# Kernel tuning notes

Measured on AMD Instinct MI355X. Metric: run time of the kernel, lower is better.

The kernel has to match this reference:

```python
"""One inference step of a 1-layer hybrid streaming encoder (parallel head groups, Hymba style).

Each layer is a single mixer sub-layer. The pre-RMSNormed input goes through ONE combined input
projection whose columns are split among three head groups. Their gated outputs are concatenated
into ONE output projection and added to the residual stream.
  A: DSA-style sparse attention (8 heads x 64). A lightweight indexer (8 heads x 32, one shared
     key of width 32, per-query head weights) scores keys; each query keeps
     k = min(256, L/4) admissible keys and gathers them. T5 relative bias, QK-norm.
  B: differential attention (4 heads; two q/k maps of width 32 each, value width 64) with a
     learned lambda, per-head sub-RMSNorm and a (1 - lambda_init) factor. T5 bias, QK-norm.
  C: cross-attention into 256 memory tokens (4 heads x 64). QK-norm, no positional bias.
Every branch output is multiplied by SiLU(gate) taken from the same input projection.
Chunk-causal masking uses CHUNK = 64.

Inputs:
  x_prompt   (BATCH, SEQ, D_MODEL)
  x_sample   (DEC_BATCH, DEC_SEQ, D_MODEL)
  mem_prompt (BATCH, 256, D_MODEL)
  cache_a_k, cache_a_v (DEPTH, DEC_BATCH, PAST_LEN, 8, 64)
  cache_a_kidx         (DEPTH, DEC_BATCH, PAST_LEN, 32)
  cache_b_k            (DEPTH, DEC_BATCH, PAST_LEN, 4, 2, 32)
  cache_b_v            (DEPTH, DEC_BATCH, PAST_LEN, 4, 64)
  cache_mem_k, cache_mem_v (DEPTH, DEC_BATCH, 256, 4, 64)
  followed by the weights.

Output tuple:
  (y_prompt (BATCH,SEQ,D),
   y_sample (DEC_BATCH,DEC_SEQ,D),
   p_a_k, p_a_v (DEPTH,BATCH,SEQ,8,64),
   p_a_kidx (DEPTH,BATCH,SEQ,32),
   p_b_k (DEPTH,BATCH,SEQ,4,2,32),
   p_b_v (DEPTH,BATCH,SEQ,4,64),
   p_mem_k, p_mem_v (DEPTH,BATCH,256,4,64),
   s_a_k, s_a_v (DEPTH,DEC_BATCH,DEC_SEQ,8,64),
   s_a_kidx (DEPTH,DEC_BATCH,DEC_SEQ,32),
   s_b_k (DEPTH,DEC_BATCH,DEC_SEQ,4,2,32),
   s_b_v (DEPTH,DEC_BATCH,DEC_SEQ,4,64))
"""
import math
import jax, jax.numpy as jnp
from jax import lax
import numpy as np

D_MODEL = 1024
BATCH = 1
SEQ = 16384
DEPTH = 1
DEC_BATCH = 32
DEC_SEQ = 64
PAST_LEN = 1024

CHUNK = 64
Q_BLOCK = 128
D_A = 64
H_A = D_MODEL // 128
H_I = 8
D_I = 32
TOPK_MAX = 256
H_B = D_MODEL // 256
D_BQK = 32
D_BV = 64
H_C = D_MODEL // 256
D_C = 64
N_MEM = 256
N_BUCKETS = 32
MAX_DIST = 128
EPS = 1e-6
NEG = -1e30
W_A = H_A * D_A
W_B = H_B * D_BV
W_C = H_C * D_C
D_MIX = W_A + W_B + W_C
SPLIT_SIZES = (W_A, W_A, W_A, W_A, H_I * D_I, D_I, H_I,
               H_B * 2 * D_BQK, H_B * 2 * D_BQK, W_B, W_B, W_C, W_C)
SPLIT_POINTS = tuple(int(v) for v in np.cumsum(SPLIT_SIZES)[:-1])
D_IN = int(sum(SPLIT_SIZES))


def rmsnorm(x, g):
    xf = x.astype(jnp.float32)
    y = xf * lax.rsqrt(jnp.mean(xf * xf, axis=-1, keepdims=True) + EPS)
    return (y * g.astype(jnp.float32)).astype(x.dtype)


def rel_bucket(rel):
    nb = N_BUCKETS // 2
    ret = jnp.where(rel > 0, nb, 0)
    n = jnp.abs(rel)
    max_exact = nb // 2
    nf = jnp.maximum(n, 1).astype(jnp.float32)
    large = max_exact + (jnp.log(nf / max_exact) / math.log(MAX_DIST / max_exact)
                         * (nb - max_exact)).astype(jnp.int32)
    large = jnp.minimum(large, nb - 1)
    return ret + jnp.where(n < max_exact, n, large)


def qkv_proj(x, ln_g, w_in, a_qn, a_kn, b_qn, b_kn, c_qn):
    bn, t, _ = x.shape
    h = rmsnorm(x, ln_g)
    aq, ak, av, ag, iq, ik, iw, bq, bk, bv, bg, cq, cg = jnp.split(h @ w_in, SPLIT_POINTS, axis=-1)
    aq = rmsnorm(aq.reshape(bn, t, H_A, D_A), a_qn)
    ak = rmsnorm(ak.reshape(bn, t, H_A, D_A), a_kn)
    av = av.reshape(bn, t, H_A, D_A)
    iq = iq.reshape(bn, t, H_I, D_I)
    bq = rmsnorm(bq.reshape(bn, t, H_B, 2, D_BQK), b_qn)
    bk = rmsnorm(bk.reshape(bn, t, H_B, 2, D_BQK), b_kn)
    bv = bv.reshape(bn, t, H_B, D_BV)
    cq = rmsnorm(cq.reshape(bn, t, H_C, D_C), c_qn)
    return aq, ak, av, ag, iq, ik, iw, bq, bk, bv, bg, cq, cg


def mem_kv(mem, mem_ln, w_mem_kv, c_kn):
    bn, m, _ = mem.shape
    mk, mv = jnp.split(rmsnorm(mem, mem_ln) @ w_mem_kv, 2, axis=-1)
    return rmsnorm(mk.reshape(bn, m, H_C, D_C), c_kn), mv.reshape(bn, m, H_C, D_C)


def dsa_attend(aq, iq, iw, ak, av, ik, q_pos, k_pos, tab, topk):
    tq = q_pos.shape[0]
    adm = (k_pos[None, :] // CHUNK) <= (q_pos[:, None] // CHUNK)
    dots = jnp.einsum('bthd,bsd->bths', iq, ik)
    score = jnp.einsum('bth,bths->bts', iw, jax.nn.relu(dots)).astype(jnp.float32)
    score = jnp.where(adm[None], score, NEG)
    _, idx = lax.top_k(score, topk)
    valid = adm[jnp.arange(tq)[None, :, None], idx]
    k_sel = jax.vmap(lambda kb, ib: kb[ib])(ak, idx)
    v_sel = jax.vmap(lambda vb, ib: vb[ib])(av, idx)
    logits = jnp.einsum('bthd,btkhd->bthk', aq, k_sel).astype(jnp.float32) * (D_A ** -0.5)
    rel = k_pos[idx] - q_pos[None, :, None]
    logits = logits + jnp.swapaxes(tab[rel_bucket(rel)], -1, -2).astype(jnp.float32)
    logits = jnp.where(valid[:, :, None, :], logits, NEG)
    p = jax.nn.softmax(logits, axis=-1).astype(av.dtype)
    return jnp.einsum('bthk,btkhd->bthd', p, v_sel)


def diff_attend(bq, bk, bv, q_pos, k_pos, tab, lam, lam_init, subln_g):
    s = jnp.einsum('bthcd,bshcd->bchts', bq, bk).astype(jnp.float32) * (D_BQK ** -0.5)
    rel = k_pos[None, :] - q_pos[:, None]
    bias = jnp.transpose(tab[rel_bucket(rel)], (2, 0, 1)).astype(jnp.float32)
    adm = (k_pos[None, :] // CHUNK) <= (q_pos[:, None] // CHUNK)
    p = jax.nn.softmax(jnp.where(adm, s + bias, NEG), axis=-1)
    attn = p[:, 0] - lam * p[:, 1]
    o = jnp.einsum('bhts,bshd->bthd', attn.astype(bv.dtype), bv)
    return rmsnorm(o, subln_g) * (1.0 - lam_init)


def mem_attend(cq, mk, mv):
    s = jnp.einsum('bthd,bmhd->bhtm', cq, mk).astype(jnp.float32) * (D_C ** -0.5)
    p = jax.nn.softmax(s, axis=-1).astype(mv.dtype)
    return jnp.einsum('bhtm,bmhd->bthd', p, mv)


def diff_lambda(lq1, lk1, lq2, lk2, lam_init):
    f32 = jnp.float32
    return (jnp.exp(jnp.sum(lq1.astype(f32) * lk1.astype(f32)))
            - jnp.exp(jnp.sum(lq2.astype(f32) * lk2.astype(f32))) + lam_init)


def merge(x, oa, ob, oc, ag, bg, cg, w_out):
    bn, t, _ = x.shape
    o = jnp.concatenate([oa.reshape(bn, t, W_A) * jax.nn.silu(ag),
                         ob.reshape(bn, t, W_B) * jax.nn.silu(bg),
                         oc.reshape(bn, t, W_C) * jax.nn.silu(cg)], axis=-1)
    return x + o @ w_out


def setup_inputs(seed: int = 0) -> dict:
    key = jax.random.key(seed)
    ks = jax.random.split(key, 32)
    f32 = jnp.float32

    def nrm(k, shape, s=1.0):
        return jax.random.normal(k, shape, f32) * s

    def gain(k, shape):
        return 1.0 + 0.02 * jax.random.normal(k, shape, f32)

    return {
        "x_prompt": nrm(ks[0], (BATCH, SEQ, D_MODEL)),
        "x_sample": nrm(ks[1], (DEC_BATCH, DEC_SEQ, D_MODEL)),
        "mem_prompt": nrm(ks[2], (BATCH, N_MEM, D_MODEL)),
        "cache_a_k": nrm(ks[3], (DEPTH, DEC_BATCH, PAST_LEN, H_A, D_A)),
        "cache_a_v": nrm(ks[4], (DEPTH, DEC_BATCH, PAST_LEN, H_A, D_A)),
        "cache_a_kidx": nrm(ks[5], (DEPTH, DEC_BATCH, PAST_LEN, D_I)),
        "cache_b_k": nrm(ks[6], (DEPTH, DEC_BATCH, PAST_LEN, H_B, 2, D_BQK)),
        "cache_b_v": nrm(ks[7], (DEPTH, DEC_BATCH, PAST_LEN, H_B, D_BV)),
        "cache_mem_k": nrm(ks[8], (DEPTH, DEC_BATCH, N_MEM, H_C, D_C)),
        "cache_mem_v": nrm(ks[9], (DEPTH, DEC_BATCH, N_MEM, H_C, D_C)),
        "rel_table": nrm(ks[10], (N_BUCKETS, H_A + H_B), 0.5),
        "ln_g": gain(ks[11], (DEPTH, D_MODEL)),
        "w_in": nrm(ks[12], (DEPTH, D_MODEL, D_IN), D_MODEL ** -0.5),
        "w_out": nrm(ks[13], (DEPTH, D_MIX, D_MODEL), D_MIX ** -0.5),
        "a_qn": gain(ks[14], (DEPTH, D_A)),
        "a_kn": gain(ks[15], (DEPTH, D_A)),
        "b_qn": gain(ks[16], (DEPTH, D_BQK)),
        "b_kn": gain(ks[17], (DEPTH, D_BQK)),
        "b_subln": gain(ks[18], (DEPTH, D_BV)),
        "lam_q1": nrm(ks[19], (DEPTH, D_BQK), 0.1),
        "lam_k1": nrm(ks[20], (DEPTH, D_BQK), 0.1),
        "lam_q2": nrm(ks[21], (DEPTH, D_BQK), 0.1),
        "lam_k2": nrm(ks[22], (DEPTH, D_BQK), 0.1),
        "c_qn": gain(ks[23], (DEPTH, D_C)),
        "c_kn": gain(ks[24], (DEPTH, D_C)),
        "mem_ln": gain(ks[25], (DEPTH, D_MODEL)),
        "w_mem_kv": nrm(ks[26], (DEPTH, D_MODEL, 2 * W_C), D_MODEL ** -0.5),
    }


def reference(x_prompt, x_sample, mem_prompt, cache_a_k, cache_a_v, cache_a_kidx, cache_b_k,
              cache_b_v, cache_mem_k, cache_mem_v, rel_table, ln_g, w_in, w_out, a_qn, a_kn,
              b_qn, b_kn, b_subln, lam_q1, lam_k1, lam_q2, lam_k2, c_qn, c_kn, mem_ln, w_mem_kv):
    tab_a = rel_table[:, :H_A]
    tab_b = rel_table[:, H_A:]

    t_p = x_prompt.shape[1]
    pos_p = jnp.arange(t_p, dtype=jnp.int32)
    topk_p = min(TOPK_MAX, t_p // 4)
    n_blk = t_p // Q_BLOCK

    def to_blocks(t):
        return jnp.moveaxis(t.reshape((t.shape[0], n_blk, Q_BLOCK) + t.shape[2:]), 1, 0)

    def from_blocks(t):
        t = jnp.moveaxis(t, 0, 1)
        return t.reshape((t.shape[0], t_p) + t.shape[3:])

    p_ak, p_av, p_aki, p_bk, p_bv, p_mk, p_mv = [], [], [], [], [], [], []
    h = x_prompt
    for l in range(DEPTH):
        lam_init = 0.8 - 0.6 * math.exp(-0.3 * l)
        lam = diff_lambda(lam_q1[l], lam_k1[l], lam_q2[l], lam_k2[l], lam_init)
        aq, ak, av, ag, iq, ik, iw, bq, bk, bv, bg, cq, cg = qkv_proj(
            h, ln_g[l], w_in[l], a_qn[l], a_kn[l], b_qn[l], b_kn[l], c_qn[l])
        mk, mv = mem_kv(mem_prompt, mem_ln[l], w_mem_kv[l], c_kn[l])
        sub_g = b_subln[l]

        def block_step(args):
            aq_b, iq_b, iw_b, bq_b, qp = args
            oa_b = dsa_attend(aq_b, iq_b, iw_b, ak, av, ik, qp, pos_p, tab_a, topk_p)
            ob_b = diff_attend(bq_b, bk, bv, qp, pos_p, tab_b, lam, lam_init, sub_g)
            return oa_b, ob_b

        oa, ob = lax.map(block_step, (to_blocks(aq), to_blocks(iq), to_blocks(iw), to_blocks(bq),
                                      pos_p.reshape(n_blk, Q_BLOCK)))
        oc = mem_attend(cq, mk, mv)
        h = merge(h, from_blocks(oa), from_blocks(ob), oc, ag, bg, cg, w_out[l])
        p_ak.append(ak); p_av.append(av); p_aki.append(ik)
        p_bk.append(bk); p_bv.append(bv); p_mk.append(mk); p_mv.append(mv)
    y_prompt = h

    t_s = x_sample.shape[1]
    past = cache_a_k.shape[2]
    l_tot = past + t_s
    q_pos_s = past + jnp.arange(t_s, dtype=jnp.int32)
    k_pos_s = jnp.arange(l_tot, dtype=jnp.int32)
    topk_s = min(TOPK_MAX, l_tot // 4)

    s_ak, s_av, s_aki, s_bk, s_bv = [], [], [], [], []
    g = x_sample
    for l in range(DEPTH):
        lam_init = 0.8 - 0.6 * math.exp(-0.3 * l)
        lam = diff_lambda(lam_q1[l], lam_k1[l], lam_q2[l], lam_k2[l], lam_init)
        aq, ak, av, ag, iq, ik, iw, bq, bk, bv, bg, cq, cg = qkv_proj(
            g, ln_g[l], w_in[l], a_qn[l], a_kn[l], b_qn[l], b_kn[l], c_qn[l])
        akf = jnp.concatenate([cache_a_k[l], ak], axis=1)
        avf = jnp.concatenate([cache_a_v[l], av], axis=1)
        ikf = jnp.concatenate([cache_a_kidx[l], ik], axis=1)
        bkf = jnp.concatenate([cache_b_k[l], bk], axis=1)
        bvf = jnp.concatenate([cache_b_v[l], bv], axis=1)

        def dsa_one(args):
            q1, i1, w1, k1, v1, ik1 = args
            return dsa_attend(q1[None], i1[None], w1[None], k1[None], v1[None], ik1[None],
                              q_pos_s, k_pos_s, tab_a, topk_s)[0]

        oa = lax.map(dsa_one, (aq, iq, iw, akf, avf, ikf))
        ob = diff_attend(bq, bkf, bvf, q_pos_s, k_pos_s, tab_b, lam, lam_init, b_subln[l])
        oc = mem_attend(cq, cache_mem_k[l], cache_mem_v[l])
        g = merge(g, oa, ob, oc, ag, bg, cg, w_out[l])
        s_ak.append(ak); s_av.append(av); s_aki.append(ik); s_bk.append(bk); s_bv.append(bv)
    y_sample = g

    p_a_k = jnp.stack(p_ak); p_a_v = jnp.stack(p_av); p_a_kidx = jnp.stack(p_aki)
    p_b_k = jnp.stack(p_bk); p_b_v = jnp.stack(p_bv)
    p_mem_k = jnp.stack(p_mk); p_mem_v = jnp.stack(p_mv)
    s_a_k = jnp.stack(s_ak); s_a_v = jnp.stack(s_av); s_a_kidx = jnp.stack(s_aki)
    s_b_k = jnp.stack(s_bk); s_b_v = jnp.stack(s_bv)
    return (y_prompt, y_sample, p_a_k, p_a_v, p_a_kidx, p_b_k, p_b_v, p_mem_k, p_mem_v,
            s_a_k, s_a_v, s_a_kidx, s_b_k, s_b_v)
```

## Files before the change

kernel.hip:

```cpp
#include <hip/hip_runtime.h>
#include <hip/hip_cooperative_groups.h>
#include <cstdio>
#include <cstdint>
namespace cg = cooperative_groups;

#define NT 256

constexpr int D = 1024, SEQ = 16384, DECB = 32, DECS = 64, PAST = 1024, NMEM = 256;
constexpr int MROWS = SEQ + DECB * DECS;
constexpr int DIN = 3880;
constexpr int LDP = 264;
constexpr int PC_IQ = 0, PC_IW = 256;
constexpr float EPS = 1e-6f;

constexpr size_t O_YP = 0, O_YS = 16777216, O_PAK = 18874368, O_PAV = 27262976, O_PAKI = 35651584, O_PBK = 36175872,
                 O_PBV = 40370176, O_PMK = 44564480, O_PMV = 44630016, O_SAK = 44695552, O_SAV = 45744128,
                 O_SAKI = 46792704, O_SBK = 46858240, O_SBV = 47382528;

typedef _Float16 h16;
typedef h16 h16x2 __attribute__((ext_vector_type(2)));
typedef h16 h16x4 __attribute__((ext_vector_type(4)));
typedef h16 h16x8 __attribute__((ext_vector_type(8)));
typedef float f32x4 __attribute__((ext_vector_type(4)));
typedef unsigned u32x4 __attribute__((ext_vector_type(4)));
typedef __bf16 bf16x8 __attribute__((ext_vector_type(8)));
typedef __bf16 bf16x2 __attribute__((ext_vector_type(2)));
typedef float f32x2 __attribute__((ext_vector_type(2)));
__device__ __forceinline__ unsigned pkbf(float a, float b) { const f32x2 v = {a, b}; return __builtin_bit_cast(unsigned, __builtin_convertvector(v, bf16x2)); }
typedef float f32x16 __attribute__((ext_vector_type(16)));

constexpr int NPAD_IN = 3968;
constexpr float LOG2E = 1.4426950408889634f;
constexpr size_t WS_XH = 0;
constexpr size_t WS_O16 = WS_XH;
constexpr size_t WS_HMH = WS_XH + (size_t)MROWS * D * 2;
constexpr size_t WS_WTIN = WS_HMH + (size_t)NMEM * D * 2;
constexpr size_t WS_WTOUT = WS_WTIN + (size_t)NPAD_IN * D * 2;
constexpr size_t WS_WTMEM = WS_WTOUT + (size_t)D * D * 2;
constexpr size_t WS_QA = WS_WTMEM + (size_t)512 * D * 2;
constexpr size_t WS_QB = WS_QA + (size_t)MROWS * 512 * 2;
constexpr size_t WS_QC = WS_QB + (size_t)MROWS * 256 * 2;
constexpr size_t WS_G = WS_QC + (size_t)MROWS * 256 * 2;
constexpr size_t WS_KB_P = WS_G + (size_t)MROWS * 1024 * 2;
constexpr size_t WS_VTB_P = WS_KB_P + (size_t)SEQ * 256 * 2;
constexpr size_t WS_MK_P = WS_VTB_P + (size_t)SEQ * 256 * 2;
constexpr size_t WS_MVT_P = WS_MK_P + (size_t)NMEM * 256 * 2;
constexpr size_t WS_KA_P = WS_MVT_P + (size_t)NMEM * 256 * 2;
constexpr size_t WS_VTA_P = WS_KA_P + (size_t)SEQ * 512 * 2;
constexpr size_t WS_MASK_P = WS_VTA_P + (size_t)SEQ * 512 * 2;
constexpr size_t WS_MASK_S = WS_MASK_P + (size_t)SEQ * 512 * 4;
constexpr size_t WS_IQ16 = WS_MASK_S + (size_t)DECB * DECS * 34 * 4;
constexpr size_t WS_IK_P = WS_IQ16 + (size_t)MROWS * 256 * 2;
constexpr size_t WS_IK_S = WS_IK_P + (size_t)SEQ * 32 * 2;
constexpr size_t WS_CTL = WS_IK_S + (size_t)DECB * (PAST + DECS) * 32 * 2;
constexpr int REDO_LD = 64;
constexpr size_t WS_REDO = WS_CTL + 256;
constexpr size_t WS_P = WS_REDO + (size_t)2048 * REDO_LD * 4;
constexpr size_t WS_END = WS_P + (size_t)MROWS * LDP * 4;

struct Params {
    const float* in[27];
    float* out;
    unsigned char* ws;
    int ph_lo, ph_hi;
};

__device__ __forceinline__ float wave_sum(float v) {
#pragma unroll
    for (int o = 1; o < 64; o <<= 1) v += __shfl_xor(v, o);
    return v;
}
__device__ __forceinline__ float wave_max(float v) {
#pragma unroll
    for (int o = 1; o < 64; o <<= 1) v = fmaxf(v, __shfl_xor(v, o));
    return v;
}
__device__ __forceinline__ float silu(float x) { return x / (1.0f + expf(-x)); }

__device__ __forceinline__ int rel_bucket(int rel) {
    const int ret = rel > 0 ? 16 : 0;
    const int n = rel < 0 ? -rel : rel;
    int b;
    if (n < 8) b = n;
    else if (n < 12) b = 8;
    else if (n < 16) b = 9;
    else if (n < 23) b = 10;
    else if (n < 32) b = 11;
    else if (n < 46) b = 12;
    else if (n < 64) b = 13;
    else if (n < 91) b = 14;
    else b = 15;
    return ret + b;
}

__device__ __forceinline__ void rms_row_h(const float* x, const float* g, h16* o, int lane) {
    const float4* xr = (const float4*)x;
    const float4* gr = (const float4*)g;
    float4 v[4];
    float s = 0.f;
#pragma unroll
    for (int j = 0; j < 4; ++j) { v[j] = xr[lane + 64 * j]; s += v[j].x * v[j].x + v[j].y * v[j].y + v[j].z * v[j].z + v[j].w * v[j].w; }
    s = wave_sum(s);
    const float r = 1.0f / sqrtf(s * (1.0f / 1024.0f) + EPS);
#pragma unroll
    for (int j = 0; j < 4; ++j) {
        const float4 gg = gr[lane + 64 * j];
        h16x4 o4; o4.x = (h16)(v[j].x * r * gg.x); o4.y = (h16)(v[j].y * r * gg.y); o4.z = (h16)(v[j].z * r * gg.z); o4.w = (h16)(v[j].w * r * gg.w);
        ((h16x4*)o)[lane + 64 * j] = o4;
    }
}

__device__ __forceinline__ void transpose_item(const float* __restrict__ W, int ldw, int c0, int nvalid, int k0, h16* __restrict__ WT, int r0, float* scr, int lane) {
#pragma unroll 8
    for (int i = 0; i < 32; ++i) {
        const int kk = 2 * i + (lane >> 5), n = lane & 31;
        scr[kk * 33 + n] = (n < nvalid) ? W[(size_t)(k0 + kk) * ldw + c0 + n] : 0.f;
    }
    asm volatile("s_waitcnt lgkmcnt(0)" ::: "memory");
    const int c = lane & 7;
#pragma unroll
    for (int j = 0; j < 4; ++j) {
        const int n = (lane >> 3) + 8 * j;
        const float* s = scr + (8 * c) * 33 + n;
        h16x8 o;
#pragma unroll
        for (int e = 0; e < 8; ++e) o[e] = (h16)s[e * 33];
        *(h16x8*)(WT + (size_t)(r0 + n) * 1024 + k0 + 8 * c) = o;
    }
    asm volatile("s_waitcnt lgkmcnt(0)" ::: "memory");
}

__device__ __forceinline__ int inproj_col(int np) { return np < 2304 ? np : (np < 3840 ? np + 40 : np - 3840 + 2304); }

__device__ void phase0(const Params& p, unsigned char* smem) {
    int tid0 = threadIdx.x; asm volatile("" : "+v"(tid0));
    const int lane = tid0 & 63, w = tid0 >> 6;
    const int gw = blockIdx.x * 4 + w, ngw = gridDim.x * 4;
    h16* XH = (h16*)(p.ws + WS_XH);
    h16* HMH = (h16*)(p.ws + WS_HMH);
    h16* WTIN = (h16*)(p.ws + WS_WTIN);
    h16* WTOUT = (h16*)(p.ws + WS_WTOUT);
    h16* WTMEM = (h16*)(p.ws + WS_WTMEM);
    float* scr = (float*)smem + w * (64 * 33);
    constexpr int N_ROWS = MROWS + NMEM;
    constexpr int I_IN = 16 * (NPAD_IN / 32), I_OUT = 16 * 32, I_MEM = 16 * 16, I_KIDX = DECB * (PAST / 64);
    for (int it = gw; it < N_ROWS + I_IN + I_OUT + I_MEM + I_KIDX; it += ngw) {
        if (it < N_ROWS) {
            const int r = it;
            if (r < SEQ) rms_row_h(p.in[0] + (size_t)r * D, p.in[11], XH + (size_t)r * D, lane);
            else if (r < MROWS) rms_row_h(p.in[1] + (size_t)(r - SEQ) * D, p.in[11], XH + (size_t)r * D, lane);
            else rms_row_h(p.in[2] + (size_t)(r - MROWS) * D, p.in[25], HMH + (size_t)(r - MROWS) * D, lane);
        } else if (it < N_ROWS + I_IN) {
            const int r = it - N_ROWS, nb = r % (NPAD_IN / 32), kb = r / (NPAD_IN / 32);
            const int np0 = nb * 32;
            int nvalid = DIN - np0; nvalid = nvalid < 0 ? 0 : (nvalid > 32 ? 32 : nvalid);
            const int c0 = nvalid > 0 ? inproj_col(np0) : 0;
            transpose_item(p.in[12], DIN, c0, nvalid, kb * 64, WTIN, np0, scr, lane);
        } else if (it < N_ROWS + I_IN + I_OUT) {
            const int r = it - N_ROWS - I_IN, nb = r % 32, kb = r / 32;
            transpose_item(p.in[13], D, nb * 32, 32, kb * 64, WTOUT, nb * 32, scr, lane);
        } else if (it < N_ROWS + I_IN + I_OUT + I_MEM) {
            const int r = it - N_ROWS - I_IN - I_OUT, nb = r % 16, kb = r / 16;
            transpose_item(p.in[26], 512, nb * 32, 32, kb * 64, WTMEM, nb * 32, scr, lane);
        } else {
            const int r = it - N_ROWS - I_IN - I_OUT - I_MEM, b = r / (PAST / 64), key = (r % (PAST / 64)) * 64 + lane;
            const f32x4* src = (const f32x4*)(p.in[5] + ((size_t)b * PAST + key) * 32);
            h16* dst = (h16*)(p.ws + WS_IK_S) + ((size_t)b * (PAST + DECS) + key) * 32;
            float ss = 0.f;
#pragma unroll
            for (int c = 0; c < 4; ++c) {
                const f32x4 x0 = src[2 * c], x1 = src[2 * c + 1];
                h16x8 o;
#pragma unroll
                for (int e = 0; e < 4; ++e) { o[e] = (h16)x0[e]; o[4 + e] = (h16)x1[e]; ss = fmaf(x0[e], x0[e], ss); ss = fmaf(x1[e], x1[e], ss); }
                *(h16x8*)(dst + 8 * c) = o;
            }
            ss = wave_max(ss);
            if (lane == 0) atomicMax((unsigned*)(p.ws + WS_CTL) + 1 + b, __float_as_uint(ss));
        }
    }
}

constexpr int CS_LD = 132;
template <class Epi>
__device__ __forceinline__ void gemm_tile(const Params& p, const h16* __restrict__ A, const h16* __restrict__ Bt, int m0, int n0, unsigned char* smem, const Epi& epi) {
    int tid = threadIdx.x; asm volatile("" : "+v"(tid));
    const int lane = tid & 63, wid = tid >> 6, wm = wid >> 1, wn = wid & 1;
    const int l31 = lane & 31, hh = lane >> 5;
    f32x16 acc[2][2];
#pragma unroll
    for (int a = 0; a < 2; ++a)
#pragma unroll
        for (int b = 0; b < 2; ++b)
#pragma unroll
            for (int r = 0; r < 16; ++r) acc[a][b][r] = 0.f;
    const unsigned char* agl[4]; const unsigned char* bgl[4]; int ldo[4];
#pragma unroll
    for (int i = 0; i < 4; ++i) {
        const int row = 32 * wid + 8 * i + (lane >> 3), slot = lane & 7, ch = slot ^ ((row >> 1) & 7);
        agl[i] = (const unsigned char*)(A + (size_t)(m0 + row) * 1024 + ch * 8);
        bgl[i] = (const unsigned char*)(Bt + (size_t)(n0 + row) * 1024 + ch * 8);
        ldo[i] = (32 * wid + 8 * i) * 128;
    }
#define GT_DMA(stage_, kt_) do { const int ko_ = ((kt_) < 15 ? (kt_) : 15) * 128; \
        _Pragma("unroll") for (int i = 0; i < 4; ++i) { \
            __builtin_amdgcn_global_load_lds((const unsigned*)(agl[i] + ko_), (__attribute__((address_space(3))) unsigned*)(smem + (stage_) * 32768 + ldo[i]), 16, 0, 0); \
            __builtin_amdgcn_global_load_lds((const unsigned*)(bgl[i] + ko_), (__attribute__((address_space(3))) unsigned*)(smem + (stage_) * 32768 + 16384 + ldo[i]), 16, 0, 0); } } while (0)
    const int sw = (l31 >> 1) & 7;
    const int arow = (wm * 64 + l31) * 128, brow = (wn * 64 + l31) * 128;
    __syncthreads();
    GT_DMA(0, 0);
    __syncthreads();
    for (int kt = 0; kt < 16; ++kt) {
        const unsigned char* As = smem + (kt & 1) * 32768; const unsigned char* Bs = As + 16384;
        GT_DMA((kt + 1) & 1, kt + 1);
#pragma unroll
        for (int s = 0; s < 4; ++s) {
            const int co = (((2 * s + hh) ^ sw) << 4);
            h16x8 a[2], b[2];
#pragma unroll
            for (int mt = 0; mt < 2; ++mt) a[mt] = *(const h16x8*)(As + arow + mt * 32 * 128 + co);
#pragma unroll
            for (int nt = 0; nt < 2; ++nt) b[nt] = *(const h16x8*)(Bs + brow + nt * 32 * 128 + co);
#pragma unroll
            for (int mt = 0; mt < 2; ++mt)
#pragma unroll
                for (int nt = 0; nt < 2; ++nt) acc[mt][nt] = __builtin_amdgcn_mfma_f32_32x32x16_f16(a[mt], b[nt], acc[mt][nt], 0, 0, 0);
        }
        __syncthreads();
    }
#undef GT_DMA
    float* Cs = (float*)smem;
#pragma unroll
    for (int mt = 0; mt < 2; ++mt)
#pragma unroll
        for (int nt = 0; nt < 2; ++nt)
#pragma unroll
            for (int r = 0; r < 16; ++r) {
                const int row = wm * 64 + mt * 32 + (r & 3) + 8 * (r >> 2) + 4 * hh, col = wn * 64 + nt * 32 + l31;
                Cs[row * CS_LD + col] = acc[mt][nt][r];
            }
    __syncthreads();
    epi(p, Cs, m0, n0, tid);
}

__device__ __forceinline__ float group_sum16(float v) { v += __shfl_xor(v, 1); v += __shfl_xor(v, 2); v += __shfl_xor(v, 4); v += __shfl_xor(v, 8); return v; }
__device__ __forceinline__ float group_sum8(float v) { v += __shfl_xor(v, 1); v += __shfl_xor(v, 2); v += __shfl_xor(v, 4); return v; }

struct Seg {
    float* bp; float* bs; int ld; int col; int norm; const float* gain;
    h16* hp; h16* hs; int hld; int hcol; float hscale;
    int vt; int head;
};

__device__ __forceinline__ Seg seg_of(const Params& p, int n0) {
    float* P = (float*)(p.ws + WS_P);
    float* out = p.out;
    h16* QA = (h16*)(p.ws + WS_QA); h16* QB = (h16*)(p.ws + WS_QB); h16* QC = (h16*)(p.ws + WS_QC); h16* G = (h16*)(p.ws + WS_G);
    Seg s; s.norm = 0; s.gain = nullptr; s.hp = nullptr; s.hs = nullptr; s.hld = 0; s.hcol = 0; s.hscale = 1.f; s.vt = 0; s.head = 0;
    s.bp = nullptr; s.bs = nullptr; s.ld = 0; s.col = 0;
#define SEG_O(op, os, ldv, c) do { s.bp = out + (op); s.bs = out + (os) - (size_t)SEQ * (ldv); s.ld = (ldv); s.col = (c); } while (0)
#define SEG_H(ptr, ldv, c, sc) do { s.hp = (ptr); s.hs = (ptr); s.hld = (ldv); s.hcol = (c); s.hscale = (sc); } while (0)
    if (n0 < 512) { s.norm = 64; s.gain = p.in[14]; SEG_H(QA, 512, n0, 0.125f * LOG2E); }
    else if (n0 < 1024) { SEG_O(O_PAK, O_SAK, 512, n0 - 512); s.norm = 64; s.gain = p.in[15]; s.hp = (h16*)(p.ws + WS_KA_P); s.hs = nullptr; s.hld = 512; s.hcol = n0 - 512; }
    else if (n0 < 1536) { SEG_O(O_PAV, O_SAV, 512, n0 - 1024); s.vt = 1; s.head = (n0 - 1024) >> 6; }
    else if (n0 < 2048) { SEG_H(G, 1024, n0 - 1536, 1.f); }
    else if (n0 < 2304) { s.bp = P; s.bs = P; s.ld = LDP; s.col = PC_IQ + n0 - 2048; SEG_H((h16*)(p.ws + WS_IQ16), 256, n0 - 2048, 1.f); }
    else if (n0 < 2560) { s.norm = 32; s.gain = p.in[16]; SEG_H(QB, 256, n0 - 2304, 0.17677669529663687f * LOG2E); }
    else if (n0 < 2816) { SEG_O(O_PBK, O_SBK, 256, n0 - 2560); s.norm = 32; s.gain = p.in[17]; s.hp = (h16*)(p.ws + WS_KB_P); s.hs = nullptr; s.hld = 256; s.hcol = n0 - 2560; }
    else if (n0 < 3072) { SEG_O(O_PBV, O_SBV, 256, n0 - 2816); s.vt = 2; s.head = (n0 - 2816) >> 6; }
    else if (n0 < 3328) { SEG_H(G, 1024, 512 + n0 - 3072, 1.f); }
    else if (n0 < 3584) { s.norm = 64; s.gain = p.in[23]; SEG_H(QC, 256, n0 - 3328, 0.125f * LOG2E); }
    else { SEG_H(G, 1024, 768 + n0 - 3584, 1.f); }
#undef SEG_O
#undef SEG_H
    return s;
}

__device__ __forceinline__ void vt_store(const float* Cs, int j, h16* dst_base, size_t ldv, int tid) {
    const int dv = tid & 63, rq = tid >> 6;
    h16* dst = dst_base + (size_t)dv * ldv + 32 * rq;
#pragma unroll
    for (int e8 = 0; e8 < 4; ++e8) {
        u32x4 o;
#pragma unroll
        for (int e = 0; e < 4; ++e) o[e] = pkbf(Cs[(32 * rq + 8 * e8 + 2 * e) * CS_LD + 64 * j + dv], Cs[(32 * rq + 8 * e8 + 2 * e + 1) * CS_LD + 64 * j + dv]);
        *(u32x4*)(dst + 8 * e8) = o;
    }
}

struct EpiIn {
    __device__ __forceinline__ void operator()(const Params& p, const float* Cs, int m0, int n0, int tid) const {
        const int cg = tid & 15, r0 = tid >> 4;
#pragma unroll 1
        for (int j = 0; j < 2; ++j) {
            const int n0j = n0 + 64 * j;
            if (n0j >= DIN) continue;
            if (n0j == 3840) {
                float* P = (float*)(p.ws + WS_P);
                float mx0 = 0.f, mx1 = 0.f;
#pragma unroll 1
                for (int i = 0; i < 8; ++i) {
                    const int rl = r0 + 16 * i, row = m0 + rl;
                    const float4 v = *(const float4*)&Cs[rl * CS_LD + 4 * cg];
                    float ss = (cg < 8) ? (v.x * v.x + v.y * v.y + v.z * v.z + v.w * v.w) : 0.f;
                    ss = group_sum8(ss);
                    if (i < 4) mx0 = fmaxf(mx0, ss); else mx1 = fmaxf(mx1, ss);
                    if (cg < 8) {
                        float* dst = (row < SEQ ? p.out + O_PAKI + (size_t)row * 32 : p.out + O_SAKI + (size_t)(row - SEQ) * 32) + 4 * cg; *(float4*)dst = v;
                        h16x4 hv; hv.x = (h16)v.x; hv.y = (h16)v.y; hv.z = (h16)v.z; hv.w = (h16)v.w;
                        h16* hd = row < SEQ ? (h16*)(p.ws + WS_IK_P) + (size_t)row * 32 : (h16*)(p.ws + WS_IK_S) + ((size_t)((row - SEQ) >> 6) * (PAST + DECS) + PAST + ((row - SEQ) & 63)) * 32;
                        *(h16x4*)(hd + 4 * cg) = hv;
                    }
                    else if (cg < 10) { *(float4*)(P + (size_t)row * LDP + PC_IW + 4 * (cg - 8)) = v; }
                }
                if (cg == 0) {
                    unsigned* ctl = (unsigned*)(p.ws + WS_CTL);
                    if (m0 < SEQ) atomicMax(ctl, __float_as_uint(fmaxf(mx0, mx1)));
                    else { const int b0 = (m0 - SEQ) >> 6; atomicMax(ctl + 1 + b0, __float_as_uint(mx0)); atomicMax(ctl + 2 + b0, __float_as_uint(mx1)); }
                }
                continue;
            }
            const Seg s = seg_of(p, n0j);
            float4 g4 = make_float4(1.f, 1.f, 1.f, 1.f);
            if (s.norm == 64) g4 = *(const float4*)(s.gain + 4 * cg);
            else if (s.norm == 32) g4 = *(const float4*)(s.gain + ((4 * cg) & 31));
#pragma unroll 1
            for (int i = 0; i < 8; ++i) {
                const int rl = r0 + 16 * i, row = m0 + rl;
                float4 v = *(const float4*)&Cs[rl * CS_LD + 64 * j + 4 * cg];
                if (s.norm) {
                    float ss = v.x * v.x + v.y * v.y + v.z * v.z + v.w * v.w;
                    float sc;
                    if (s.norm == 64) { ss = group_sum16(ss); sc = 1.0f / sqrtf(ss * (1.0f / 64.0f) + EPS); }
                    else { ss = group_sum8(ss); sc = 1.0f / sqrtf(ss * (1.0f / 32.0f) + EPS); }
                    v.x *= sc * g4.x; v.y *= sc * g4.y; v.z *= sc * g4.z; v.w *= sc * g4.w;
                }
                if (s.bp) *(float4*)((row < SEQ ? s.bp : s.bs) + (size_t)row * s.ld + s.col + 4 * cg) = v;
                h16* hb = row < SEQ ? s.hp : s.hs;
                if (hb) {
                    h16x4 hv; hv.x = (h16)(v.x * s.hscale); hv.y = (h16)(v.y * s.hscale); hv.z = (h16)(v.z * s.hscale); hv.w = (h16)(v.w * s.hscale);
                    *(h16x4*)(hb + (size_t)row * s.hld + s.hcol + 4 * cg) = hv;
                }
            }
            if (s.vt == 2 && m0 < SEQ) vt_store(Cs, j, (h16*)(p.ws + WS_VTB_P) + (size_t)(s.head * 64) * SEQ + m0, SEQ, tid);
            if (s.vt == 1 && m0 < SEQ) vt_store(Cs, j, (h16*)(p.ws + WS_VTA_P) + (size_t)(s.head * 64) * SEQ + m0, SEQ, tid);
        }
    }
};

struct EpiMem {
    __device__ __forceinline__ void operator()(const Params& p, const float* Cs, int m0, int n0, int tid) const {
        const int cg = tid & 15, r0 = tid >> 4;
#pragma unroll 1
        for (int j = 0; j < 2; ++j) {
            const int n0j = n0 + 64 * j;
            const bool isk = n0j < 256;
            const float4 g4 = isk ? *(const float4*)(p.in[24] + 4 * cg) : make_float4(1.f, 1.f, 1.f, 1.f);
#pragma unroll 1
            for (int i = 0; i < 8; ++i) {
                const int rl = r0 + 16 * i, row = m0 + rl;
                float4 v = *(const float4*)&Cs[rl * CS_LD + 64 * j + 4 * cg];
                if (isk) {
                    float ss = group_sum16(v.x * v.x + v.y * v.y + v.z * v.z + v.w * v.w);
                    const float sc = 1.0f / sqrtf(ss * (1.0f / 64.0f) + EPS);
                    v.x *= sc * g4.x; v.y *= sc * g4.y; v.z *= sc * g4.z; v.w *= sc * g4.w;
                    h16x4 hv; hv.x = (h16)v.x; hv.y = (h16)v.y; hv.z = (h16)v.z; hv.w = (h16)v.w;
                    *(h16x4*)((h16*)(p.ws + WS_MK_P) + (size_t)row * 256 + n0j + 4 * cg) = hv;
                }
                float* dst = p.out + (isk ? O_PMK : O_PMV) + (size_t)row * 256 + (isk ? n0j : n0j - 256) + 4 * cg;
                *(float4*)dst = v;
            }
            if (!isk) vt_store(Cs, j, (h16*)(p.ws + WS_MVT_P) + (size_t)(((n0j - 256) >> 6) * 64) * NMEM + m0, NMEM, tid);
        }
    }
};

struct EpiOut {
    __device__ __forceinline__ void operator()(const Params& p, const float* Cs, int m0, int n0, int tid) const {
        const int cg = tid & 15, r0 = tid >> 4;
#pragma unroll 1
        for (int i = 0; i < 8; ++i) {
            const int rl = r0 + 16 * i, row = m0 + rl;
            const float* x = (row < SEQ ? p.in[0] + (size_t)row * D : p.in[1] + (size_t)(row - SEQ) * D) + n0 + 4 * cg;
            float* y = (row < SEQ ? p.out + O_YP + (size_t)row * D : p.out + O_YS + (size_t)(row - SEQ) * D) + n0 + 4 * cg;
#pragma unroll
            for (int j = 0; j < 2; ++j) {
                const float4 v = *(const float4*)&Cs[rl * CS_LD + 64 * j + 4 * cg];
                const float4 xv = *(const float4*)(x + 64 * j);
                *(float4*)(y + 64 * j) = make_float4(xv.x + v.x, xv.y + v.y, xv.z + v.z, xv.w + v.w);
            }
        }
    }
};

__device__ void phase1(const Params& p, unsigned char* smem) {
    const h16* XH = (const h16*)(p.ws + WS_XH);
    const h16* HMH = (const h16*)(p.ws + WS_HMH);
    const h16* WTIN = (const h16*)(p.ws + WS_WTIN);
    const h16* WTMEM = (const h16*)(p.ws + WS_WTMEM);
    const EpiIn ein{}; const EpiMem emem{};
    const int G = gridDim.x;
    if ((G & 7) == 0) {
        const int xcd = blockIdx.x & 7, local = blockIdx.x >> 3, LG = G >> 3;
        for (int lin = local; lin < 6 * 96; lin += LG) {
            const int rgroup = lin / 96, rem = lin % 96, chalf = rem / 48, rem2 = rem % 48, r = rem2 >> 4, c = chalf * 16 + (rem2 & 15);
            if (c >= 31) continue;
            const int rt = xcd + 8 * (rgroup * 3 + r);
            gemm_tile(p, XH, WTIN, rt * 128, c * 128, smem, ein);
        }
        if (blockIdx.x < 8) { const int rt = blockIdx.x / 4, ct = blockIdx.x % 4; gemm_tile(p, HMH, WTMEM, rt * 128, ct * 128, smem, emem); }
    } else {
        constexpr int NCT = NPAD_IN / 128, NRT = MROWS / 128;
        constexpr int N_IN = NCT * NRT, N_MEM = 2 * 4;
        for (int it = blockIdx.x; it < N_IN + N_MEM; it += gridDim.x) {
            if (it < N_IN) { const int rt = it / NCT, ct = it % NCT; gemm_tile(p, XH, WTIN, rt * 128, ct * 128, smem, ein); }
            else { const int im = it - N_IN, rt = im / 4, ct = im % 4; gemm_tile(p, HMH, WTMEM, rt * 128, ct * 128, smem, emem); }
        }
    }
}

struct KeySrc {
    const float* cache; const float* fresh; int past; int ld;
    __device__ __forceinline__ const float* row(int k) const { return k < past ? cache + (size_t)k * ld : fresh + (size_t)(k - past) * ld; }
};

__device__ __forceinline__ unsigned fkey(float f) { const unsigned u = __float_as_uint(f); return (u & 0x80000000u) ? ~u : (u | 0x80000000u); }

struct SmemDsa {
    float sc[16384];
    float iq[256]; float iw[8];
    unsigned hist[256]; unsigned mw[512];
    int wcnt[4]; int wcnt2[4]; int misc[4];
};

__device__ void select_item(const Params& p, unsigned char* smem, int item) {
    SmemDsa& S = *(SmemDsa*)smem;
    int tid = threadIdx.x; asm volatile("" : "+v"(tid));
    const int lane = tid & 63, w = tid >> 6;
    const float* P = (const float*)(p.ws + WS_P);
    int row, N, mst; KeySrc ki; unsigned* mout;
    if (item < SEQ) {
        row = item; N = 64 * (item / 64 + 1);
        ki = KeySrc{nullptr, p.out + O_PAKI, 0, 32};
        mout = (unsigned*)(p.ws + WS_MASK_P) + item; mst = SEQ;
    } else {
        const int bt = item - SEQ, b = bt / DECS;
        row = item; N = PAST + DECS;
        ki = KeySrc{p.in[5] + (size_t)b * PAST * 32, p.out + O_SAKI + (size_t)b * DECS * 32, PAST, 32};
        mout = (unsigned*)(p.ws + WS_MASK_S) + (size_t)bt * 34; mst = 1;
    }
    const int nw = N / 32;
    __syncthreads();
    if (N <= 256) {
        if (tid < nw) mout[(size_t)tid * mst] = 0xffffffffu;
        return;
    }
    S.iq[tid] = P[(size_t)row * LDP + PC_IQ + tid];
    if (tid < 8) S.iw[tid] = P[(size_t)row * LDP + PC_IW + tid];
    S.mw[tid] = 0u; S.mw[tid + 256] = 0u;
    __syncthreads();
    for (int k = tid; k < N; k += NT) {
        const float4* kr = (const float4*)ki.row(k);
        float kd[32];
#pragma unroll
        for (int i = 0; i < 8; ++i) { const float4 t4 = kr[i]; kd[4 * i] = t4.x; kd[4 * i + 1] = t4.y; kd[4 * i + 2] = t4.z; kd[4 * i + 3] = t4.w; }
        float score = 0.f;
#pragma unroll 1
        for (int h = 0; h < 8; ++h) {
            float d = 0.f;
#pragma unroll
            for (int i = 0; i < 32; ++i) d = fmaf(S.iq[h * 32 + i], kd[i], d);
            score = fmaf(S.iw[h], fmaxf(d, 0.f), score);
        }
        S.sc[k] = score;
    }
    __syncthreads();
    unsigned prefix = 0; int remaining = 256;
    for (int pass = 0; pass < 4; ++pass) {
        const int shift = 24 - 8 * pass;
        S.hist[tid] = 0;
        __syncthreads();
        for (int k = tid; k < N; k += NT) {
            const unsigned key = fkey(S.sc[k]);
            if (pass == 0 || (key >> (shift + 8)) == prefix) atomicAdd(&S.hist[(key >> shift) & 255u], 1u);
        }
        __syncthreads();
        const int hv = (int)S.hist[tid];
        int x = hv;
#pragma unroll
        for (int o = 1; o < 64; o <<= 1) { const int y = __shfl_down(x, o); if (lane + o < 64) x += y; }
        if (lane == 0) S.wcnt[w] = x;
        __syncthreads();
        int above = x - hv;
        for (int w2 = w + 1; w2 < 4; ++w2) above += S.wcnt[w2];
        if (above < remaining && remaining <= above + hv) { S.misc[0] = (int)((prefix << 8) | (unsigned)tid); S.misc[1] = remaining - above; }
        __syncthreads();
        prefix = (unsigned)S.misc[0]; remaining = S.misc[1];
        __syncthreads();
    }
    const unsigned T = prefix; const int r = remaining;
    int base_eq = 0;
    const unsigned long long lt = (lane == 0) ? 0ull : (~0ull >> (64 - lane));
    for (int k0 = 0; k0 < N; k0 += NT) {
        const int k = k0 + tid;
        const unsigned key = (k < N) ? fkey(S.sc[k]) : 0u;
        const bool gt = (k < N) && key > T, eq = (k < N) && key == T;
        const unsigned long long beq = __ballot(eq);
        const int eqpre = __popcll(beq & lt);
        if (lane == 0) S.wcnt[w] = __popcll(beq);
        __syncthreads();
        int eqbase = base_eq, eqtot = 0;
        for (int w2 = 0; w2 < 4; ++w2) { const int c = S.wcnt[w2]; if (w2 < w) eqbase += c; eqtot += c; }
        const bool sel = gt || (eq && (eqbase + eqpre) < r);
        const unsigned long long bs = __ballot(sel);
        if (lane == 0) S.mw[(k0 >> 5) + 2 * w] = (unsigned)bs;
        if (lane == 32) S.mw[(k0 >> 5) + 2 * w + 1] = (unsigned)(bs >> 32);
        base_eq += eqtot;
        __syncthreads();
    }
    for (int i = tid; i < nw; i += NT) mout[(size_t)i * mst] = S.mw[i];
}

typedef float f32x4m __attribute__((ext_vector_type(4)));
constexpr int CAND_CAP = 120;
struct SelSm {
    unsigned hist[16][1025];
    float cand_s[16][CAND_CAP]; int cand_k[16][CAND_CAP];
    int cnt[16]; int bstar[16]; int nabove[16]; int ovf[16];
};

__device__ __forceinline__ void score_tile(const h16x8& a, const h16x8 (&bq)[8], const float (&wq)[8], float (&sc)[4]) {
    sc[0] = 0.f; sc[1] = 0.f; sc[2] = 0.f; sc[3] = 0.f;
#pragma unroll
    for (int h = 0; h < 8; ++h) {
        f32x4m z = {0.f, 0.f, 0.f, 0.f};
        const f32x4m d = __builtin_amdgcn_mfma_f32_16x16x32_f16(a, bq[h], z, 0, 0, 0);
#pragma unroll
        for (int i = 0; i < 4; ++i) { const int bits = (int)__float_as_uint(d[i]); sc[i] = fmaf(wq[h], __uint_as_float((unsigned)(bits > 0 ? bits : 0)), sc[i]); }
    }
}

__device__ __forceinline__ int bin_of(float sc, float inv, float off) {
    const int b = min(max((int)fmaf(sc, inv, off), 0), 1021);
    int sgn;
    asm("v_med3_i32 %0, %1, -1, 1" : "=v"(sgn) : "v"(sc));
    return b + sgn + 1;
}

__device__ __forceinline__ void select_unit(const Params& p, unsigned char* smem, int u) {
    SelSm& S = *(SelSm*)smem;
    int tid = threadIdx.x; asm volatile("" : "+v"(tid));
    const int lane = tid & 63, w = __builtin_amdgcn_readfirstlane(tid >> 6), q = lane & 15, g = lane >> 4;
    int row0, N, ldm, ldw, kslot; const h16* IK; unsigned* mask;
    if (u < 1024) {
        const int q0 = 16 * (1023 - u);
        row0 = q0; N = 64 * (q0 / 64 + 1); IK = (const h16*)(p.ws + WS_IK_P); mask = (unsigned*)(p.ws + WS_MASK_P) + q0; ldm = 1; ldw = SEQ; kslot = 0;
    } else {
        const int bu = u - 1024, b = bu >> 2, t0 = 16 * (bu & 3);
        row0 = SEQ + 64 * b + t0; N = PAST + DECS; IK = (const h16*)(p.ws + WS_IK_S) + (size_t)b * (PAST + DECS) * 32;
        mask = (unsigned*)(p.ws + WS_MASK_S) + (size_t)(64 * b + t0) * 34; ldm = 34; ldw = 1; kslot = 1 + b;
    }
    const int nw = N / 32;
    __syncthreads();
    if (N <= 256) {
        for (int i = tid; i < 16 * nw; i += NT) mask[(size_t)(i & 15) * ldm + (size_t)(i >> 4) * ldw] = 0xffffffffu;
        return;
    }
    for (int i = tid; i < 16 * 1025; i += NT) ((unsigned*)S.hist)[i] = 0u;
    if (tid < 16) { S.cnt[tid] = 0; S.ovf[tid] = 0; S.bstar[tid] = 0; S.nabove[tid] = 0; }
    const int rowq = row0 + q;
    const h16* IQ = (const h16*)(p.ws + WS_IQ16) + (size_t)rowq * 256 + 8 * g;
    const float* Pf = (const float*)(p.ws + WS_P) + (size_t)rowq * LDP + PC_IW;
    h16x8 bq[8]; float wq[8];
    float hi = 0.f, lo = 0.f;
#pragma unroll
    for (int h = 0; h < 8; ++h) {
        bq[h] = *(const h16x8*)(IQ + h * 32);
        wq[h] = Pf[h];
        float n2 = 0.f;
#pragma unroll
        for (int e = 0; e < 8; ++e) { const float x = (float)bq[h][e]; n2 = fmaf(x, x, n2); }
        n2 += __shfl_xor(n2, 16); n2 += __shfl_xor(n2, 32);
        const float t = wq[h] * sqrtf(n2);
        if (t > 0.f) hi += t; else lo += t;
    }
    const float kmax = sqrtf(__uint_as_float(((const unsigned*)(p.ws + WS_CTL))[kslot])) * 1.01f;
    hi = hi * kmax + 1e-6f; lo = lo * kmax - 1e-6f;
    const float inv = 1022.0f / fmaxf(hi - lo, 1e-20f), off = -lo * inv;
    __syncthreads();
    const h16* ikp = IK + (size_t)q * 32 + 8 * g;
    const int ngw = (nw - w + 3) >> 2;
#define SEL_LD(dst0, dst1, it_) do { const int gi_ = w + 4 * ((it_) < ngw ? (it_) : ngw - 1); \
        dst0 = *(const h16x8*)(ikp + (size_t)(32 * gi_) * 32); dst1 = *(const h16x8*)(ikp + (size_t)(32 * gi_ + 16) * 32); } while (0)
#define SEL_GROUP_A(x0, x1) do { _Pragma("unroll") for (int t = 0; t < 2; ++t) { \
            float sc[4]; score_tile(t == 0 ? x0 : x1, bq, wq, sc); \
            _Pragma("unroll") for (int i = 0; i < 4; ++i) { const int b = bin_of(sc[i], inv, off); atomicAdd(&S.hist[q][b], 1u); } } } while (0)
    {
        h16x8 a0, a1, b0, b1, c0, c1;
        SEL_LD(a0, a1, 0); SEL_LD(b0, b1, 1); SEL_LD(c0, c1, 2);
        asm volatile("" ::: "memory");
        for (int it = 0; it < ngw; it += 3) {
            SEL_GROUP_A(a0, a1);
            asm volatile("" ::: "memory"); SEL_LD(a0, a1, it + 3); asm volatile("" ::: "memory");
            if (it + 1 < ngw) SEL_GROUP_A(b0, b1);
            asm volatile("" ::: "memory"); SEL_LD(b0, b1, it + 4); asm volatile("" ::: "memory");
            if (it + 2 < ngw) SEL_GROUP_A(c0, c1);
            asm volatile("" ::: "memory"); SEL_LD(c0, c1, it + 5); asm volatile("" ::: "memory");
        }
    }
#undef SEL_GROUP_A
    __syncthreads();
    for (int qq = 0; qq < 4; ++qq) {
        const int qi = 4 * w + qq;
        unsigned c = 0;
#pragma unroll
        for (int e = 0; e < 16; ++e) c += S.hist[qi][16 * lane + e];
        int x = (int)c;
#pragma unroll
        for (int o = 1; o < 64; o <<= 1) { const int y = __shfl_down(x, o); if (lane + o < 64) x += y; }
        const int above = x - (int)c;
        if (above < 256 && 256 <= above + (int)c) {
            int acc = above, bs = 16 * lane;
            for (int e = 15; e >= 0; --e) {
                const int v = (int)S.hist[qi][16 * lane + e];
                if (acc + v >= 256) { bs = 16 * lane + e; break; }
                acc += v;
            }
            S.bstar[qi] = bs; S.nabove[qi] = acc;
        }
    }
    __syncthreads();
    const int bst = S.bstar[q];
    unsigned* mrow = (unsigned*)S.hist;
    {
        h16x8 a0, a1, b0, b1, c0, c1;
        SEL_LD(a0, a1, 0); SEL_LD(b0, b1, 1); SEL_LD(c0, c1, 2);
        asm volatile("" ::: "memory");
        for (int it = 0; it < ngw; it += 3) {
#pragma unroll
          for (int gg = 0; gg < 3; ++gg) {
           if (gg == 0 || it + gg < ngw) {
            const int grp = w + 4 * (it + gg);
            unsigned word = 0u;
#pragma unroll
            for (int t = 0; t < 2; ++t) {
                const int k0 = 32 * grp + 16 * t;
                float sc[4]; score_tile(gg == 0 ? (t == 0 ? a0 : a1) : gg == 1 ? (t == 0 ? b0 : b1) : (t == 0 ? c0 : c1), bq, wq, sc);
                unsigned nib = 0u;
#pragma unroll
                for (int i = 0; i < 4; ++i) {
                    const int b = bin_of(sc[i], inv, off);
                    if (b > bst) nib |= 1u << i;
                    else if (b == bst) {
                        const int pos = atomicAdd(&S.cnt[q], 1);
                        if (pos < CAND_CAP) { S.cand_s[q][pos] = sc[i]; S.cand_k[q][pos] = k0 + 4 * g + i; }
                    }
                }
                unsigned v = nib << (4 * g);
                v |= (unsigned)__shfl_xor((int)v, 16); v |= (unsigned)__shfl_xor((int)v, 32);
                word |= v << (16 * t);
            }
            if (g == 0) mrow[q * 512 + grp] = word;
           }
            asm volatile("" ::: "memory");
            if (gg == 0) SEL_LD(a0, a1, it + 3); else if (gg == 1) SEL_LD(b0, b1, it + 4); else SEL_LD(c0, c1, it + 5);
            asm volatile("" ::: "memory");
          }
        }
    }
#undef SEL_LD
    __syncthreads();
    for (int qq = 0; qq < 4; ++qq) {
        const int qi = 4 * w + qq;
        const int m = S.cnt[qi], r = 256 - S.nabove[qi];
        if (m > CAND_CAP) { if (lane == 0) S.ovf[qi] = 1; continue; }
        const int nparts = m > 64 ? 2 : 1;
        for (int part = 0; part < nparts; ++part) {
            const int me = lane + 64 * part;
            const float s_me = me < m ? S.cand_s[qi][me] : 0.f;
            const int k_me = me < m ? S.cand_k[qi][me] : 0;
            int rank = 0;
#pragma unroll 4
            for (int j = 0; j < m; ++j) { const float sj = S.cand_s[qi][j]; const int kj = S.cand_k[qi][j]; rank += (sj > s_me || (sj == s_me && kj < k_me)) ? 1 : 0; }
            if (me < m && rank < r) atomicOr(&mrow[qi * 512 + (k_me >> 5)], 1u << (k_me & 31));
        }
    }
    __syncthreads();
    for (int i = tid; i < 16 * nw; i += NT) { const int qi = i & 15, wd = i >> 4; mask[(size_t)qi * ldm + (size_t)wd * ldw] = mrow[qi * 512 + wd]; }
    __syncthreads();
    if (tid == 0) {
        unsigned* fl = (unsigned*)(p.ws + WS_REDO) + (size_t)blockIdx.x * REDO_LD;
        unsigned n = fl[0];
        for (int qi = 0; qi < 16; ++qi) if (S.ovf[qi] && n + 1 < (unsigned)REDO_LD) { fl[1 + n] = (unsigned)(row0 + qi); ++n; }
        fl[0] = n;
    }
}

constexpr int ATT_TB_OFF = 32768;
constexpr int ATT_MASK_OFF = ATT_TB_OFF + 1024 + 16;
constexpr int ATT_LUT_OFF = ATT_MASK_OFF + 4096;
constexpr int ATT_LDS = ATT_LUT_OFF + 4096;

__device__ __forceinline__ int pi32(int r) { return (r & 0x13) | ((r & 4) << 1) | ((r & 8) >> 1); }
__device__ __forceinline__ unsigned pkrtz(float a, float b) { return __builtin_bit_cast(unsigned, __builtin_amdgcn_cvt_pkrtz(a, b)); }

struct AttnUnit {
    int row0, nrows, ntiles, qpos0, head;
    const h16* Kh; const h16* VTh; int ldk; int ldv;
    const float* Kc; const float* Vc; const float* Kn; const float* Vn; int ldf; int ntc;
    const unsigned* mask; int ldm;
};

template <int MODE, bool F32SRC, int NQ>
__device__ __forceinline__ void attn_unit(const Params& p, unsigned char* smem, const AttnUnit& U, float lam) {
    int tid = threadIdx.x; asm volatile("" : "+v"(tid));
    const int lane = tid & 63, w = __builtin_amdgcn_readfirstlane(tid >> 6), l31 = lane & 31, hh = lane >> 5;
    const int wq = (MODE == 1) ? (w & 1) : w, cmap = (MODE == 1) ? (w >> 1) : 0;
    const int qb = wq * 32 * NQ;
    const bool active = qb < U.nrows;
    const int chunk_w = (U.qpos0 + qb) >> 6;
    float* tb = (float*)(smem + ATT_TB_OFF);
    __syncthreads();
    if (MODE != 2) {
        if (tid < 255) { const int hc = (MODE == 0 ? U.head : 8 + U.head); tb[tid] = (p.in[10][rel_bucket(tid - 191) * 12 + hc] - p.in[10][15 * 12 + hc]) * LOG2E; }
    }
    if (MODE == 0) {
        u32x4 e4;
#pragma unroll
        for (int e = 0; e < 4; ++e) { const int t2 = (tid >> (2 * e)) & 3; e4[e] = ((t2 & 1) ? 0x0000ffffu : 0u) | ((t2 & 2) ? 0xffff0000u : 0u); }
        ((u32x4*)(smem + ATT_LUT_OFF))[tid] = e4;
    }
    constexpr int NQF = (MODE == 1) ? 2 : 4;
    h16x8 qf[NQ][NQF];
#pragma unroll
    for (int nq = 0; nq < NQ; ++nq) {
        if (active) {
            const int rowq = U.row0 + qb + 32 * nq + l31;
            const h16* Qb = (MODE == 0) ? (const h16*)(p.ws + WS_QA) + (size_t)rowq * 512 + U.head * 64
                          : (MODE == 1) ? (const h16*)(p.ws + WS_QB) + (size_t)rowq * 256 + U.head * 64 + 32 * cmap
                                        : (const h16*)(p.ws + WS_QC) + (size_t)rowq * 256 + U.head * 64;
#pragma unroll
            for (int s = 0; s < NQF; ++s) qf[nq][s] = *(const h16x8*)(Qb + 16 * s + 8 * hh);
        } else {
#pragma unroll
            for (int s = 0; s < NQF; ++s)
#pragma unroll
                for (int e = 0; e < 8; ++e) qf[nq][s][e] = (h16)0.f;
        }
    }
    f32x16 O[NQ][2];
    float lsum[NQ];
    const u32x4* lut = (const u32x4*)(smem + ATT_LUT_OFF);
#pragma unroll
    for (int nq = 0; nq < NQ; ++nq) {
        lsum[nq] = 0.f;
#pragma unroll
        for (int m = 0; m < 2; ++m)
#pragma unroll
            for (int r = 0; r < 16; ++r) O[nq][m][r] = 0.f;
    }
    int crow[2], cch[2], so[2];
#pragma unroll
    for (int i = 0; i < 2; ++i) { const int c = tid + 256 * i; crow[i] = c >> 3; cch[i] = c & 7; so[i] = crow[i] * 128 + ((cch[i] ^ ((crow[i] >> 1) & 7)) << 4); }
#define ATT_STAGE_F32(b, j) do { \
        unsigned char* kt_ = smem + (b) * 16384; unsigned char* vt_ = kt_ + 8192; \
        const float* kb_ = ((j) < U.ntc) ? U.Kc + (size_t)(64 * (j)) * U.ldf : U.Kn + (size_t)(64 * ((j) - U.ntc)) * U.ldf; \
        const float* vb_ = ((j) < U.ntc) ? U.Vc + (size_t)(64 * (j)) * U.ldf : U.Vn + (size_t)(64 * ((j) - U.ntc)) * U.ldf; \
        { f32x4 f_[2][2]; \
          _Pragma("unroll") for (int i = 0; i < 2; ++i) { const float* ks_ = kb_ + (size_t)crow[i] * U.ldf + cch[i] * 8; f_[i][0] = *(const f32x4*)ks_; f_[i][1] = *(const f32x4*)(ks_ + 4); } \
          _Pragma("unroll") for (int i = 0; i < 2; ++i) { h16x8 hk_; _Pragma("unroll") for (int e = 0; e < 4; ++e) { hk_[e] = (h16)f_[i][0][e]; hk_[4 + e] = (h16)f_[i][1][e]; } \
            *(h16x8*)(kt_ + so[i]) = hk_; } } \
        asm volatile("" ::: "memory"); \
        { f32x4 f_[2][2]; \
          _Pragma("unroll") for (int i = 0; i < 2; ++i) { const float* vs_ = vb_ + (size_t)crow[i] * U.ldf + cch[i] * 8; f_[i][0] = *(const f32x4*)vs_; f_[i][1] = *(const f32x4*)(vs_ + 4); } \
          _Pragma("unroll") for (int i = 0; i < 2; ++i) { const int key_ = crow[i]; \
            _Pragma("unroll") for (int e = 0; e < 8; ++e) { const int dv_ = 8 * cch[i] + e; \
                *(__bf16*)(vt_ + dv_ * 128 + (((key_ >> 3) ^ ((dv_ >> 1) & 7)) << 4) + (key_ & 7) * 2) = (__bf16)(e < 4 ? f_[i][0][e] : f_[i][1][e - 4]); } } } } while (0)
    f32x4 fk_[2][2], fv_[2][2];
#define ATT_LD_F32(j) do { \
        const float* kb_ = ((j) < U.ntc) ? U.Kc + (size_t)(64 * (j)) * U.ldf : U.Kn + (size_t)(64 * ((j) - U.ntc)) * U.ldf; \
        const float* vb_ = ((j) < U.ntc) ? U.Vc + (size_t)(64 * (j)) * U.ldf : U.Vn + (size_t)(64 * ((j) - U.ntc)) * U.ldf; \
        _Pragma("unroll") for (int i = 0; i < 2; ++i) { const float* ks_ = kb_ + (size_t)crow[i] * U.ldf + cch[i] * 8; fk_[i][0] = *(const f32x4*)ks_; fk_[i][1] = *(const f32x4*)(ks_ + 4); \
                                                        const float* vs_ = vb_ + (size_t)crow[i] * U.ldf + cch[i] * 8; fv_[i][0] = *(const f32x4*)vs_; fv_[i][1] = *(const f32x4*)(vs_ + 4); } } while (0)
#define ATT_ST_F32(b) do { \
        unsigned char* kt_ = smem + (b) * 16384; unsigned char* vt_ = kt_ + 8192; \
        _Pragma("unroll") for (int i = 0; i < 2; ++i) { h16x8 hk_; _Pragma("unroll") for (int e = 0; e < 4; ++e) { hk_[e] = (h16)fk_[i][0][e]; hk_[4 + e] = (h16)fk_[i][1][e]; } \
            *(h16x8*)(kt_ + so[i]) = hk_; } \
        _Pragma("unroll") for (int i = 0; i < 2; ++i) { const int key_ = crow[i]; \
            _Pragma("unroll") for (int e = 0; e < 8; ++e) { const int dv_ = 8 * cch[i] + e; \
                *(__bf16*)(vt_ + dv_ * 128 + (((key_ >> 3) ^ ((dv_ >> 1) & 7)) << 4) + (key_ & 7) * 2) = (__bf16)(e < 4 ? fv_[i][0][e] : fv_[i][1][e - 4]); } } } while (0)
    const int drow0 = 16 * w + (lane >> 3), drow1 = drow0 + 8;
    const int dch0 = (lane & 7) ^ ((drow0 >> 1) & 7), dch1 = (lane & 7) ^ ((drow1 >> 1) & 7);
    const unsigned char* kbase = F32SRC ? nullptr : (const unsigned char*)U.Kh;
    const unsigned char* vbase = F32SRC ? nullptr : (const unsigned char*)U.VTh;
    const unsigned kof0 = (unsigned)(drow0 * U.ldk + dch0 * 8) * 2u, kof1 = (unsigned)(drow1 * U.ldk + dch1 * 8) * 2u;
    const size_t vof0 = ((size_t)drow0 * U.ldv + dch0 * 8) * 2, vof1 = ((size_t)drow1 * U.ldv + dch1 * 8) * 2;
    const int dmo0 = (16 * w) * 128, dmo1 = (16 * w + 8) * 128;
#define ATT_DMA(b, j) do { \
        const unsigned char* kt_ = kbase + (size_t)(64 * (j)) * U.ldk * 2; const unsigned char* vt_ = vbase + (size_t)(64 * (j)) * 2; \
        __builtin_amdgcn_global_load_lds((const unsigned*)(kt_ + kof0), (__attribute__((address_space(3))) unsigned*)(smem + (b) * 16384 + dmo0), 16, 0, 0); \
        __builtin_amdgcn_global_load_lds((const unsigned*)(vt_ + vof0), (__attribute__((address_space(3))) unsigned*)(smem + (b) * 16384 + 8192 + dmo0), 16, 0, 0); \
        __builtin_amdgcn_global_load_lds((const unsigned*)(kt_ + kof1), (__attribute__((address_space(3))) unsigned*)(smem + (b) * 16384 + dmo1), 16, 0, 0); \
        __builtin_amdgcn_global_load_lds((const unsigned*)(vt_ + vof1), (__attribute__((address_space(3))) unsigned*)(smem + (b) * 16384 + 8192 + dmo1), 16, 0, 0); } while (0)
    const unsigned* mq = (MODE == 0 && NQ == 2) ? U.mask + qb + lane : nullptr;
#define ATT_MASK_DMA(b, j) do { \
        __builtin_amdgcn_global_load_lds(mq + (size_t)(2 * (j)) * SEQ, (__attribute__((address_space(3))) unsigned*)(smem + ATT_MASK_OFF + (((b) * 4 + w) * 2) * 256), 4, 0, 0); \
        __builtin_amdgcn_global_load_lds(mq + (size_t)(2 * (j) + 1) * SEQ, (__attribute__((address_space(3))) unsigned*)(smem + ATT_MASK_OFF + (((b) * 4 + w) * 2 + 1) * 256), 4, 0, 0); } while (0)
    if constexpr (MODE == 0 && NQ == 2) { ATT_MASK_DMA(0, 0); }
    if constexpr (!F32SRC) { ATT_DMA(0, 0); } else { ATT_STAGE_F32(0, 0); }
    const unsigned* mrow[NQ];
    unsigned mwn[NQ][2];
#pragma unroll
    for (int nq = 0; nq < NQ; ++nq) {
        mrow[nq] = (MODE == 0 && NQ == 1) ? U.mask + (size_t)(qb + 32 * nq + l31) * U.ldm : nullptr;
        mwn[nq][0] = 0xffffffffu; mwn[nq][1] = 0xffffffffu;
        if (MODE == 0 && NQ == 1) { mwn[nq][0] = mrow[nq][0]; mwn[nq][1] = mrow[nq][1]; }
    }
    __syncthreads();
    const int pil = pi32(l31), ksw = (pil >> 1) & 7, vsw = (l31 >> 1) & 7;
    const int jlast = U.ntiles - 1;
    for (int j = 0; j < U.ntiles; ++j) {
        const int buf = j & 1;
        const int jn = j < jlast ? j + 1 : jlast;
        unsigned mw[NQ][2];
#pragma unroll
        for (int nq = 0; nq < NQ; ++nq) {
            if (NQ == 1) {
                mw[nq][0] = mwn[nq][0] >> (8 * hh); mw[nq][1] = mwn[nq][1] >> (8 * hh);
                if (MODE == 0) { mwn[nq][0] = mrow[nq][2 * jn]; mwn[nq][1] = mrow[nq][2 * jn + 1]; }
            } else {
                mw[nq][0] = 0xffffffffu; mw[nq][1] = 0xffffffffu;
                if (MODE == 0) {
                    const unsigned* ml = (const unsigned*)(smem + ATT_MASK_OFF + ((buf * 4 + w) * 2) * 256) + 32 * nq + l31;
                    mw[nq][0] = ml[0] >> (8 * hh); mw[nq][1] = ml[64] >> (8 * hh);
                }
            }
        }
        if constexpr (MODE == 0 && NQ == 2) { ATT_MASK_DMA(buf ^ 1, jn); }
        if constexpr (!F32SRC) ATT_DMA(buf ^ 1, jn);
        if constexpr (F32SRC) { ATT_LD_F32(jn); }
        if (active && (MODE == 2 || j <= chunk_w)) {
            const unsigned char* Kt = smem + buf * 16384;
            const unsigned char* Vt = Kt + 8192;
            const bool near = (MODE != 2) && (j >= chunk_w - 2);
#pragma unroll
            for (int u = 0; u < 2; ++u) {
                const unsigned char* kp = Kt + (32 * u + pil) * 128;
                bf16x8 pf[NQ][2];
                h16x8 kf[NQF];
#pragma unroll
                for (int s = 0; s < NQF; ++s) { const int ch = (MODE == 1) ? (4 * cmap + 2 * s + hh) : (2 * s + hh); kf[s] = *(const h16x8*)(kp + ((ch ^ ksw) << 4)); }
#pragma unroll
                for (int nq = 0; nq < NQ; ++nq) {
                    f32x16 S;
#pragma unroll
                    for (int r = 0; r < 16; ++r) S[r] = 0.f;
#pragma unroll
                    for (int s = 0; s < NQF; ++s) S = __builtin_amdgcn_mfma_f32_32x32x16_f16(kf[s], qf[nq][s], S, 0, 0, 0);
                    if (near) {
                        const int base = 64 * j + 32 * u + 8 * hh - (U.qpos0 + qb + 32 * nq + l31) + 191;
#pragma unroll
                        for (int i = 0; i < 16; ++i) S[i] += tb[base + (i & 7) + 16 * (i >> 3)];
                    }
#pragma unroll
                    for (int i = 0; i < 16; ++i) S[i] = __builtin_amdgcn_exp2f(S[i]);
#pragma unroll
                    for (int s2 = 0; s2 < 2; ++s2) {
                        u32x4 pk;
                        u32x4 mk4 = {0xffffffffu, 0xffffffffu, 0xffffffffu, 0xffffffffu};
                        if (MODE == 0) mk4 = lut[(mw[nq][u] >> (16 * s2)) & 0xffu];
#pragma unroll
                        for (int e = 0; e < 4; ++e) {
                            unsigned v = pkbf(S[8 * s2 + 2 * e], S[8 * s2 + 2 * e + 1]);
                            if (MODE == 0) v &= mk4[e];
                            lsum[nq] = __builtin_amdgcn_fdot2_f32_bf16(__builtin_bit_cast(bf16x2, v), __builtin_bit_cast(bf16x2, 0x3f803f80u), lsum[nq], false);
                            pk[e] = v;
                        }
                        pf[nq][s2] = __builtin_bit_cast(bf16x8, pk);
                    }
                }
#pragma unroll
                for (int m = 0; m < 2; ++m)
#pragma unroll
                    for (int s2 = 0; s2 < 2; ++s2) {
                        const bf16x8 vfr = *(const bf16x8*)(Vt + (32 * m + l31) * 128 + (((2 * (2 * u + s2) + hh) ^ vsw) << 4));
#pragma unroll
                        for (int nq = 0; nq < NQ; ++nq) O[nq][m] = __builtin_amdgcn_mfma_f32_32x32x16_bf16(vfr, pf[nq][s2], O[nq][m], 0, 0, 0);
                    }
            }
        }
        if constexpr (F32SRC) { ATT_ST_F32(buf ^ 1); }
        __syncthreads();
    }
#undef ATT_STAGE_F32
#undef ATT_LD_F32
#undef ATT_ST_F32
#undef ATT_DMA
#undef ATT_MASK_DMA
    float inv[NQ];
#pragma unroll
    for (int nq = 0; nq < NQ; ++nq) { const float l = lsum[nq] + __shfl_xor(lsum[nq], 32); inv[nq] = 1.0f / l; }
    if (MODE == 1) {
        float* X = (float*)smem;
        if (cmap == 1) {
#pragma unroll
            for (int nq = 0; nq < NQ; ++nq)
#pragma unroll
                for (int m = 0; m < 2; ++m)
#pragma unroll
                    for (int i = 0; i < 16; ++i) X[((wq * NQ + nq) * 32 + m * 16 + i) * 64 + lane] = O[nq][m][i] * inv[nq];
        }
        __syncthreads();
        if (cmap == 1) return;
#pragma unroll
        for (int nq = 0; nq < NQ; ++nq)
#pragma unroll
            for (int m = 0; m < 2; ++m)
#pragma unroll
                for (int i = 0; i < 16; ++i) O[nq][m][i] = O[nq][m][i] * inv[nq] - lam * X[((wq * NQ + nq) * 32 + m * 16 + i) * 64 + lane];
    } else {
        if (!active) return;
#pragma unroll
        for (int nq = 0; nq < NQ; ++nq)
#pragma unroll
            for (int m = 0; m < 2; ++m)
#pragma unroll
                for (int i = 0; i < 16; ++i) O[nq][m][i] *= inv[nq];
    }
    const int colbase = (MODE == 0 ? 0 : (MODE == 1 ? 512 : 768)) + U.head * 64;
#pragma unroll
    for (int nq = 0; nq < NQ; ++nq) {
        const int rowq = U.row0 + qb + 32 * nq + l31;
        const h16* G = (const h16*)(p.ws + WS_G) + (size_t)rowq * 1024 + colbase;
        h16* Oo = (h16*)(p.ws + WS_O16) + (size_t)rowq * 1024 + colbase;
        float sc = 1.f;
        if (MODE == 1) {
            float ss = 0.f;
#pragma unroll
            for (int m = 0; m < 2; ++m)
#pragma unroll
                for (int i = 0; i < 16; ++i) ss = fmaf(O[nq][m][i], O[nq][m][i], ss);
            ss += __shfl_xor(ss, 32);
            sc = (1.0f / sqrtf(ss * (1.0f / 64.0f) + EPS)) * 0.8f;
        }
#pragma unroll
        for (int m = 0; m < 2; ++m)
#pragma unroll
            for (int g4 = 0; g4 < 4; ++g4) {
                const int dv = 32 * m + 8 * g4 + 4 * hh;
                const h16x4 gv = *(const h16x4*)(G + dv);
                h16x4 o4;
#pragma unroll
                for (int e = 0; e < 4; ++e) {
                    float o = O[nq][m][4 * g4 + e];
                    if (MODE == 1) o = o * sc * p.in[18][dv + e];
                    o4[e] = (h16)(o * silu((float)gv[e]));
                }
                *(h16x4*)(Oo + dv) = o4;
            }
    }
}

__device__ __forceinline__ AttnUnit unit_zero() {
    AttnUnit U; U.row0 = 0; U.nrows = 0; U.ntiles = 0; U.qpos0 = 0; U.head = 0; U.Kh = nullptr; U.VTh = nullptr; U.ldk = 0; U.ldv = 0;
    U.Kc = nullptr; U.Vc = nullptr; U.Kn = nullptr; U.Vn = nullptr; U.ldf = 0; U.ntc = 0; U.mask = nullptr; U.ldm = 0; return U;
}
__device__ __forceinline__ void unit_a_prompt(const Params& p, unsigned char* smem, int g, int head) {
    AttnUnit U = unit_zero();
    U.row0 = 256 * g; U.nrows = 256; U.ntiles = 4 * g + 4; U.qpos0 = 256 * g; U.head = head;
    U.Kh = (const h16*)(p.ws + WS_KA_P) + head * 64; U.ldk = 512;
    U.VTh = (const h16*)(p.ws + WS_VTA_P) + (size_t)(head * 64) * SEQ; U.ldv = SEQ;
    U.mask = (const unsigned*)(p.ws + WS_MASK_P) + 256 * g; U.ldm = 0;
    attn_unit<0, false, 2>(p, smem, U, 0.f);
}
__device__ __forceinline__ void unit_b_prompt(const Params& p, unsigned char* smem, int g, int head, float lam) {
    AttnUnit U = unit_zero();
    U.row0 = 128 * g; U.nrows = 128; U.ntiles = 2 * g + 2; U.qpos0 = 128 * g; U.head = head;
    U.Kh = (const h16*)(p.ws + WS_KB_P) + head * 64; U.ldk = 256;
    U.VTh = (const h16*)(p.ws + WS_VTB_P) + (size_t)(head * 64) * SEQ; U.ldv = SEQ;
    attn_unit<1, false, 2>(p, smem, U, lam);
}
__device__ __forceinline__ void unit_a_sample(const Params& p, unsigned char* smem, int b, int head) {
    AttnUnit U = unit_zero();
    U.row0 = SEQ + 64 * b; U.nrows = 64; U.ntiles = 17; U.qpos0 = PAST; U.head = head;
    U.Kc = p.in[3] + (size_t)b * PAST * 512 + head * 64; U.Vc = p.in[4] + (size_t)b * PAST * 512 + head * 64;
    U.Kn = p.out + O_SAK + (size_t)b * DECS * 512 + head * 64; U.Vn = p.out + O_SAV + (size_t)b * DECS * 512 + head * 64;
    U.ldf = 512; U.ntc = 16;
    U.mask = (const unsigned*)(p.ws + WS_MASK_S) + (size_t)(64 * b) * 34; U.ldm = 34;
    attn_unit<0, true, 1>(p, smem, U, 0.f);
}
__device__ __forceinline__ void unit_b_sample(const Params& p, unsigned char* smem, int b, int head, float lam) {
    AttnUnit U = unit_zero();
    U.row0 = SEQ + 64 * b; U.nrows = 64; U.ntiles = 17; U.qpos0 = PAST; U.head = head;
    U.Kc = p.in[6] + (size_t)b * PAST * 256 + head * 64; U.Vc = p.in[7] + (size_t)b * PAST * 256 + head * 64;
    U.Kn = p.out + O_SBK + (size_t)b * DECS * 256 + head * 64; U.Vn = p.out + O_SBV + (size_t)b * DECS * 256 + head * 64;
    U.ldf = 256; U.ntc = 16;
    attn_unit<1, true, 1>(p, smem, U, lam);
}
__device__ __forceinline__ void unit_c_prompt(const Params& p, unsigned char* smem, int g, int head) {
    AttnUnit U = unit_zero();
    U.row0 = 128 * g; U.nrows = 128; U.ntiles = 4; U.head = head;
    U.Kh = (const h16*)(p.ws + WS_MK_P) + head * 64; U.ldk = 256;
    U.VTh = (const h16*)(p.ws + WS_MVT_P) + (size_t)(head * 64) * NMEM; U.ldv = NMEM;
    attn_unit<2, false, 1>(p, smem, U, 0.f);
}
__device__ __forceinline__ void unit_c_sample(const Params& p, unsigned char* smem, int b, int head) {
    AttnUnit U = unit_zero();
    U.row0 = SEQ + 64 * b; U.nrows = 64; U.ntiles = 4; U.head = head;
    U.Kc = p.in[8] + (size_t)b * NMEM * 256 + head * 64; U.Vc = p.in[9] + (size_t)b * NMEM * 256 + head * 64;
    U.Kn = U.Kc; U.Vn = U.Vc; U.ldf = 256; U.ntc = 4;
    attn_unit<2, true, 1>(p, smem, U, 0.f);
}

#define ZIGZAG_LOOP(NALL) for (int zk_ = 0, pos_ = 0; zk_ * (int)gridDim.x < (NALL); ++zk_) \
    if ((pos_ = (zk_ & 1) ? (zk_ + 1) * (int)gridDim.x - 1 - (int)blockIdx.x : zk_ * (int)gridDim.x + (int)blockIdx.x) < (NALL))

__device__ __forceinline__ float diff_lambda_of(const Params& p) {
    float s1 = 0.f, s2 = 0.f;
    for (int i = 0; i < 32; ++i) { s1 = fmaf(p.in[19][i], p.in[20][i], s1); s2 = fmaf(p.in[21][i], p.in[22][i], s2); }
    return expf(s1) - expf(s2) + 0.2f;
}

__device__ void phase2(const Params& p, unsigned char* smem) {
    const float lam = diff_lambda_of(p);
    constexpr int N_SP = 1024, N_BS = 128, N_CS = 128, N_SS = 128, N_CP = 512;
    constexpr int N_ALL = N_SP + N_BS + N_CS + N_SS + N_CP;
    ZIGZAG_LOOP(N_ALL) {
        int it = pos_;
        {
            const int ss = it - (N_SP + N_BS + N_CS);
            const int su = it < N_SP ? it : ((ss >= 0 && ss < N_SS) ? 1024 + ss : -1);
            if (su >= 0) { select_unit(p, smem, su); continue; }
        }
        it -= N_SP;
        if (it < N_BS) { unit_b_sample(p, smem, it >> 2, it & 3, lam); continue; }
        it -= N_BS;
        if (it < N_CS) { unit_c_sample(p, smem, it >> 2, it & 3); continue; }
        it -= N_CS + N_SS;
        unit_c_prompt(p, smem, it >> 2, it & 3);
    }
    {
        __syncthreads();
        const unsigned* fl = (const unsigned*)(p.ws + WS_REDO) + (size_t)blockIdx.x * REDO_LD;
        const unsigned n = __builtin_amdgcn_readfirstlane((int)__hip_atomic_load(fl, __ATOMIC_RELAXED, __HIP_MEMORY_SCOPE_AGENT));
        for (unsigned i = 0; i < n; ++i) {
            const int row = __builtin_amdgcn_readfirstlane((int)__hip_atomic_load(fl + 1 + i, __ATOMIC_RELAXED, __HIP_MEMORY_SCOPE_AGENT));
            select_item(p, smem, row);
        }
    }
}

__device__ void phase3(const Params& p, unsigned char* smem) {
    const float lam = diff_lambda_of(p);
    const int G = gridDim.x;
    for (int i0 = blockIdx.x; i0 < 512; i0 += G) {
        const int i = (G == 512 && i0 >= 256) ? 8 * (95 - (i0 >> 3)) + (i0 & 7) : i0;
        { const int g = 63 - (i >> 3), head = i & 7; unit_a_prompt(p, smem, g, head); }
        { const int r = 511 - i, g = 127 - (r >> 2), head = r & 3; unit_b_prompt(p, smem, g, head, lam); }
        if (i >= 256) { const int s = i - 256; unit_a_sample(p, smem, s >> 3, s & 7); }
    }
}

__device__ void phase4(const Params& p, unsigned char* smem) {
    const h16* O16 = (const h16*)(p.ws + WS_O16);
    const h16* WTOUT = (const h16*)(p.ws + WS_WTOUT);
    constexpr int NCT = D / 128, NRT = MROWS / 128;
    const EpiOut eo{};
    const int G = gridDim.x;
    if ((G & 7) == 0) {
        const int xcd = blockIdx.x & 7, local = blockIdx.x >> 3, LG = G >> 3;
        for (int lin = local; lin < (NRT / 8) * NCT; lin += LG) {
            const int rt = xcd + 8 * (lin / NCT), ct = lin % NCT;
            gemm_tile(p, O16, WTOUT, rt * 128, ct * 128, smem, eo);
        }
    } else {
        for (int it = blockIdx.x; it < NCT * NRT; it += gridDim.x) {
            const int rt = it / NCT, ct = it % NCT;
            gemm_tile(p, O16, WTOUT, rt * 128, ct * 128, smem, eo);
        }
    }
}

constexpr int SMEM_BYTES = 80 * 1024;

__device__ __forceinline__ void grid_barrier(unsigned* cnt, unsigned target) {
    asm volatile("s_waitcnt vmcnt(0)" ::: "memory");
    __syncthreads();
    if (threadIdx.x == 0) {
        __builtin_amdgcn_fence(__ATOMIC_RELEASE, "agent");
        asm volatile("s_waitcnt vmcnt(0)" ::: "memory");
        __hip_atomic_fetch_add(cnt, 1u, __ATOMIC_RELAXED, __HIP_MEMORY_SCOPE_AGENT);
        while (__hip_atomic_load(cnt, __ATOMIC_RELAXED, __HIP_MEMORY_SCOPE_AGENT) < target) __builtin_amdgcn_s_sleep(2);
        __builtin_amdgcn_fence(__ATOMIC_ACQUIRE, "agent");
        asm volatile("s_waitcnt vmcnt(0)" ::: "memory");
    }
    __syncthreads();
}

__global__ void __launch_bounds__(NT, 2) fwd_kernel(Params p) {
    __shared__ __attribute__((aligned(16))) unsigned char smem[SMEM_BYTES];
    static_assert(ATT_LDS <= SMEM_BYTES && sizeof(SmemDsa) <= SMEM_BYTES && sizeof(SelSm) <= SMEM_BYTES && CS_LD * 128 * 4 <= SMEM_BYTES, "smem");
    unsigned nbar = 0;
#define SEAM() grid_barrier((unsigned*)(p.ws + WS_CTL) + 48, ++nbar * gridDim.x)
    phase0(p, smem);
    if (p.ph_lo > 0) cg::this_grid().sync(); else SEAM();
    phase1(p, smem); SEAM();
    phase2(p, smem); SEAM();
    phase3(p, smem); SEAM();
    phase4(p, smem);
#undef SEAM
}

extern "C" void kernel_launch(void* const* d_in, const int* in_sizes, int n_in, void* d_out, int out_size, void* d_ws, size_t ws_size, hipStream_t stream) {
    static int grid_blocks = 0;
    if (!grid_blocks) {
        int dev = 0, cus = 0, per_cu = 0;
        (void)hipGetDevice(&dev);
        (void)hipDeviceGetAttribute(&cus, hipDeviceAttributeMultiprocessorCount, dev);
        (void)hipOccupancyMaxActiveBlocksPerMultiprocessor(&per_cu, fwd_kernel, NT, 0);
        if (per_cu < 1) per_cu = 1;
        if (per_cu > (160 * 1024) / SMEM_BYTES) per_cu = (160 * 1024) / SMEM_BYTES;
        grid_blocks = cus * per_cu;
        if (ws_size < WS_END) fprintf(stderr, "kernel_launch: workspace too small: %zu < %zu\n", ws_size, (size_t)WS_END);
    }
    if (ws_size < WS_END) return;
    (void)hipMemsetAsync((unsigned char*)d_ws + WS_CTL, 0, 256 + (size_t)2048 * REDO_LD * 4, stream);
    Params p{};
    for (int i = 0; i < 27; ++i) p.in[i] = (const float*)d_in[i];
    p.out = (float*)d_out; p.ws = (unsigned char*)d_ws;
    p.ph_lo = 0; p.ph_hi = 5;
    void* args[] = {&p};
    hipError_t e = hipLaunchCooperativeKernel((void*)fwd_kernel, dim3(grid_blocks), dim3(NT), args, 0, stream);
    if (e != hipSuccess) fprintf(stderr, "cooperative launch failed: %s (grid %d)\n", hipGetErrorString(e), grid_blocks);
}
```

Before: 1.594 ms.

## Add hierarchical XCD barrier, dynamic work queues, DPP reductions and selection tweaks

Replaces the flat grid barrier with a two-level per-XCD barrier, and moves phase2 small units, top-k overflow redo rows and phase3 sample-attention units onto global atomic work queues so they are balanced dynamically. It also swaps shuffle reductions for DPP and readlane reductions and uses hardware rsq, rcp and exp2 intrinsics. Loads in transposes and epilogues are batched into registers, and the mask LUT lookup is hoisted. Candidate lists move into the histogram LDS with a larger capacity, and a byte-wise mask layout removes the cross-lane shuffles. This adds complex spin-wait protocols with timeouts, which carries correctness and deadlock risk.

```diff
diff --git a/kernel.hip b/kernel.hip
--- a/kernel.hip
+++ b/kernel.hip
@@ -53,9 +53,15 @@
 constexpr size_t WS_IK_P = WS_IQ16 + (size_t)MROWS * 256 * 2;
 constexpr size_t WS_IK_S = WS_IK_P + (size_t)SEQ * 32 * 2;
 constexpr size_t WS_CTL = WS_IK_S + (size_t)DECB * (PAST + DECS) * 32 * 2;
+constexpr int SMEM_BYTES = 80 * 1024;
 constexpr int REDO_LD = 64;
 constexpr size_t WS_REDO = WS_CTL + 256;
-constexpr size_t WS_P = WS_REDO + (size_t)2048 * REDO_LD * 4;
+constexpr size_t WS_RQ = WS_REDO + 16384;
+constexpr int RQ_ITEMS = 256, RQ_CAP = MROWS;
+constexpr size_t WS_ZSPAN = 16384 + (size_t)(RQ_ITEMS + RQ_CAP) * 4;
+static_assert(WS_ZSPAN % 256 == 0, "alignment of what follows");
+constexpr size_t WS_XBAR = WS_REDO;
+constexpr size_t WS_P = WS_REDO + WS_ZSPAN;
 constexpr size_t WS_END = WS_P + (size_t)MROWS * LDP * 4;
 
 struct Params {
@@ -65,17 +71,19 @@
     int ph_lo, ph_hi;
 };
 
+template <int CTRL> __device__ __forceinline__ float dpp_mov(float v) {
+    return __builtin_bit_cast(float, __builtin_amdgcn_update_dpp(0, __builtin_bit_cast(int, v), CTRL, 0xF, 0xF, true));
+}
+__device__ __forceinline__ float lane_f(float v, int l) { return __builtin_bit_cast(float, __builtin_amdgcn_readlane(__builtin_bit_cast(int, v), l)); }
 __device__ __forceinline__ float wave_sum(float v) {
-#pragma unroll
-    for (int o = 1; o < 64; o <<= 1) v += __shfl_xor(v, o);
-    return v;
+    v += dpp_mov<0xB1>(v); v += dpp_mov<0x4E>(v); v += dpp_mov<0x141>(v); v += dpp_mov<0x140>(v);
+    return (lane_f(v, 0) + lane_f(v, 16)) + (lane_f(v, 32) + lane_f(v, 48));
 }
 __device__ __forceinline__ float wave_max(float v) {
-#pragma unroll
-    for (int o = 1; o < 64; o <<= 1) v = fmaxf(v, __shfl_xor(v, o));
-    return v;
-}
-__device__ __forceinline__ float silu(float x) { return x / (1.0f + expf(-x)); }
+    v = fmaxf(v, dpp_mov<0xB1>(v)); v = fmaxf(v, dpp_mov<0x4E>(v)); v = fmaxf(v, dpp_mov<0x141>(v)); v = fmaxf(v, dpp_mov<0x140>(v));
+    return fmaxf(fmaxf(lane_f(v, 0), lane_f(v, 16)), fmaxf(lane_f(v, 32), lane_f(v, 48)));
+}
+__device__ __forceinline__ float silu(float x) { return x * __builtin_amdgcn_rcpf(1.0f + __builtin_amdgcn_exp2f(-1.4426950408889634f * x)); }
 
 __device__ __forceinline__ int rel_bucket(int rel) {
     const int ret = rel > 0 ? 16 : 0;
@@ -101,7 +109,7 @@
 #pragma unroll
     for (int j = 0; j < 4; ++j) { v[j] = xr[lane + 64 * j]; s += v[j].x * v[j].x + v[j].y * v[j].y + v[j].z * v[j].z + v[j].w * v[j].w; }
     s = wave_sum(s);
-    const float r = 1.0f / sqrtf(s * (1.0f / 1024.0f) + EPS);
+    const float r = __builtin_amdgcn_rsqf(s * (1.0f / 1024.0f) + EPS);
 #pragma unroll
     for (int j = 0; j < 4; ++j) {
         const float4 gg = gr[lane + 64 * j];
@@ -111,11 +119,14 @@
 }
 
 __device__ __forceinline__ void transpose_item(const float* __restrict__ W, int ldw, int c0, int nvalid, int k0, h16* __restrict__ WT, int r0, float* scr, int lane) {
-#pragma unroll 8
+    float wv[32];
+#pragma unroll
     for (int i = 0; i < 32; ++i) {
         const int kk = 2 * i + (lane >> 5), n = lane & 31;
-        scr[kk * 33 + n] = (n < nvalid) ? W[(size_t)(k0 + kk) * ldw + c0 + n] : 0.f;
-    }
+        wv[i] = (n < nvalid) ? W[(size_t)(k0 + kk) * ldw + c0 + n] : 0.f;
+    }
+#pragma unroll
+    for (int i = 0; i < 32; ++i) { const int kk = 2 * i + (lane >> 5), n = lane & 31; scr[kk * 33 + n] = wv[i]; }
     asm volatile("s_waitcnt lgkmcnt(0)" ::: "memory");
     const int c = lane & 7;
 #pragma unroll
@@ -167,9 +178,12 @@
             const f32x4* src = (const f32x4*)(p.in[5] + ((size_t)b * PAST + key) * 32);
             h16* dst = (h16*)(p.ws + WS_IK_S) + ((size_t)b * (PAST + DECS) + key) * 32;
             float ss = 0.f;
+            f32x4 xin[8];
+#pragma unroll
+            for (int c = 0; c < 8; ++c) xin[c] = src[c];
 #pragma unroll
             for (int c = 0; c < 4; ++c) {
-                const f32x4 x0 = src[2 * c], x1 = src[2 * c + 1];
+                const f32x4 x0 = xin[2 * c], x1 = xin[2 * c + 1];
                 h16x8 o;
 #pragma unroll
                 for (int e = 0; e < 4; ++e) { o[e] = (h16)x0[e]; o[4 + e] = (h16)x1[e]; ss = fmaf(x0[e], x0[e], ss); ss = fmaf(x1[e], x1[e], ss); }
@@ -244,8 +258,11 @@
     epi(p, Cs, m0, n0, tid);
 }
 
-__device__ __forceinline__ float group_sum16(float v) { v += __shfl_xor(v, 1); v += __shfl_xor(v, 2); v += __shfl_xor(v, 4); v += __shfl_xor(v, 8); return v; }
-__device__ __forceinline__ float group_sum8(float v) { v += __shfl_xor(v, 1); v += __shfl_xor(v, 2); v += __shfl_xor(v, 4); return v; }
+template <int CTRL> __device__ __forceinline__ float dpp_f(float v) {
+    return __builtin_bit_cast(float, __builtin_amdgcn_update_dpp(0, __builtin_bit_cast(int, v), CTRL, 0xF, 0xF, true));
+}
+__device__ __forceinline__ float group_sum8(float v) { v += dpp_f<0xB1>(v); v += dpp_f<0x4E>(v); v += dpp_f<0x141>(v); return v; }
+__device__ __forceinline__ float group_sum16(float v) { v = group_sum8(v); v += dpp_f<0x140>(v); return v; }
 
 struct Seg {
     float* bp; float* bs; int ld; int col; int norm; const float* gain;
@@ -332,8 +349,8 @@
                 if (s.norm) {
                     float ss = v.x * v.x + v.y * v.y + v.z * v.z + v.w * v.w;
                     float sc;
-                    if (s.norm == 64) { ss = group_sum16(ss); sc = 1.0f / sqrtf(ss * (1.0f / 64.0f) + EPS); }
-                    else { ss = group_sum8(ss); sc = 1.0f / sqrtf(ss * (1.0f / 32.0f) + EPS); }
+                    if (s.norm == 64) { ss = group_sum16(ss); sc = __builtin_amdgcn_rsqf(ss * (1.0f / 64.0f) + EPS); }
+                    else { ss = group_sum8(ss); sc = __builtin_amdgcn_rsqf(ss * (1.0f / 32.0f) + EPS); }
                     v.x *= sc * g4.x; v.y *= sc * g4.y; v.z *= sc * g4.z; v.w *= sc * g4.w;
                 }
                 if (s.bp) *(float4*)((row < SEQ ? s.bp : s.bs) + (size_t)row * s.ld + s.col + 4 * cg) = v;
@@ -363,7 +380,7 @@
                 float4 v = *(const float4*)&Cs[rl * CS_LD + 64 * j + 4 * cg];
                 if (isk) {
                     float ss = group_sum16(v.x * v.x + v.y * v.y + v.z * v.z + v.w * v.w);
-                    const float sc = 1.0f / sqrtf(ss * (1.0f / 64.0f) + EPS);
+                    const float sc = __builtin_amdgcn_rsqf(ss * (1.0f / 64.0f) + EPS);
                     v.x *= sc * g4.x; v.y *= sc * g4.y; v.z *= sc * g4.z; v.w *= sc * g4.w;
                     h16x4 hv; hv.x = (h16)v.x; hv.y = (h16)v.y; hv.z = (h16)v.z; hv.w = (h16)v.w;
                     *(h16x4*)((h16*)(p.ws + WS_MK_P) + (size_t)row * 256 + n0j + 4 * cg) = hv;
@@ -379,16 +396,22 @@
 struct EpiOut {
     __device__ __forceinline__ void operator()(const Params& p, const float* Cs, int m0, int n0, int tid) const {
         const int cg = tid & 15, r0 = tid >> 4;
-#pragma unroll 1
+        f32x4 xv[8][2];
+#pragma unroll
+        for (int i = 0; i < 8; ++i) {
+            const int row = m0 + r0 + 16 * i;
+            const float* x = (row < SEQ ? p.in[0] + (size_t)row * D : p.in[1] + (size_t)(row - SEQ) * D) + n0 + 4 * cg;
+#pragma unroll
+            for (int j = 0; j < 2; ++j) xv[i][j] = *(const f32x4*)(x + 64 * j);
+        }
+#pragma unroll
         for (int i = 0; i < 8; ++i) {
             const int rl = r0 + 16 * i, row = m0 + rl;
-            const float* x = (row < SEQ ? p.in[0] + (size_t)row * D : p.in[1] + (size_t)(row - SEQ) * D) + n0 + 4 * cg;
             float* y = (row < SEQ ? p.out + O_YP + (size_t)row * D : p.out + O_YS + (size_t)(row - SEQ) * D) + n0 + 4 * cg;
 #pragma unroll
             for (int j = 0; j < 2; ++j) {
-                const float4 v = *(const float4*)&Cs[rl * CS_LD + 64 * j + 4 * cg];
-                const float4 xv = *(const float4*)(x + 64 * j);
-                *(float4*)(y + 64 * j) = make_float4(xv.x + v.x, xv.y + v.y, xv.z + v.z, xv.w + v.w);
+                const f32x4 v = *(const f32x4*)&Cs[rl * CS_LD + 64 * j + 4 * cg];
+                *(f32x4*)(y + 64 * j) = xv[i][j] + v;
             }
         }
     }
@@ -523,10 +546,9 @@
 }
 
 typedef float f32x4m __attribute__((ext_vector_type(4)));
-constexpr int CAND_CAP = 120;
+constexpr int CAND_CAP = 256;
 struct SelSm {
     unsigned hist[16][1025];
-    float cand_s[16][CAND_CAP]; int cand_k[16][CAND_CAP];
     int cnt[16]; int bstar[16]; int nabove[16]; int ovf[16];
 };
 
@@ -586,6 +608,7 @@
         if (t > 0.f) hi += t; else lo += t;
     }
     const float kmax = sqrtf(__uint_as_float(((const unsigned*)(p.ws + WS_CTL))[kslot])) * 1.01f;
+    if (hi == 0.f) lo *= fmaxf(0.0625f, fminf(1.f, 1024.f / (float)N));
     hi = hi * kmax + 1e-6f; lo = lo * kmax - 1e-6f;
     const float inv = 1022.0f / fmaxf(hi - lo, 1e-20f), off = -lo * inv;
     __syncthreads();
@@ -633,6 +656,10 @@
     __syncthreads();
     const int bst = S.bstar[q];
     unsigned* mrow = (unsigned*)S.hist;
+    constexpr int MROW_LD = 513;
+    static_assert(16 * MROW_LD * 4 + 16 * CAND_CAP * 8 <= (int)sizeof(S.hist), "mask rows + candidate lists inside the histogram");
+    float* cand_s = (float*)((unsigned char*)S.hist + 16 * MROW_LD * 4);
+    int* cand_k = (int*)(cand_s + 16 * CAND_CAP);
     {
         h16x8 a0, a1, b0, b1, c0, c1;
         SEL_LD(a0, a1, 0); SEL_LD(b0, b1, 1); SEL_LD(c0, c1, 2);
@@ -642,7 +669,7 @@
           for (int gg = 0; gg < 3; ++gg) {
            if (gg == 0 || it + gg < ngw) {
             const int grp = w + 4 * (it + gg);
-            unsigned word = 0u;
+            unsigned byte = 0u;
 #pragma unroll
             for (int t = 0; t < 2; ++t) {
                 const int k0 = 32 * grp + 16 * t;
@@ -654,14 +681,12 @@
                     if (b > bst) nib |= 1u << i;
                     else if (b == bst) {
                         const int pos = atomicAdd(&S.cnt[q], 1);
-                        if (pos < CAND_CAP) { S.cand_s[q][pos] = sc[i]; S.cand_k[q][pos] = k0 + 4 * g + i; }
+                        if (pos < CAND_CAP) { cand_s[q * CAND_CAP + pos] = sc[i]; cand_k[q * CAND_CAP + pos] = k0 + 4 * g + i; }
                     }
                 }
-                unsigned v = nib << (4 * g);
-                v |= (unsigned)__shfl_xor((int)v, 16); v |= (unsigned)__shfl_xor((int)v, 32);
-                word |= v << (16 * t);
+                byte |= nib << (4 * t);
             }
-            if (g == 0) mrow[q * 512 + grp] = word;
+            ((unsigned char*)mrow)[(q * MROW_LD + grp) * 4 + g] = (unsigned char)byte;
            }
             asm volatile("" ::: "memory");
             if (gg == 0) SEL_LD(a0, a1, it + 3); else if (gg == 1) SEL_LD(b0, b1, it + 4); else SEL_LD(c0, c1, it + 5);
@@ -675,25 +700,35 @@
         const int qi = 4 * w + qq;
         const int m = S.cnt[qi], r = 256 - S.nabove[qi];
         if (m > CAND_CAP) { if (lane == 0) S.ovf[qi] = 1; continue; }
-        const int nparts = m > 64 ? 2 : 1;
+        const int nparts = (m + 63) >> 6;
         for (int part = 0; part < nparts; ++part) {
             const int me = lane + 64 * part;
-            const float s_me = me < m ? S.cand_s[qi][me] : 0.f;
-            const int k_me = me < m ? S.cand_k[qi][me] : 0;
+            const float s_me = me < m ? cand_s[qi * CAND_CAP + me] : 0.f;
+            const int k_me = me < m ? cand_k[qi * CAND_CAP + me] : 0;
             int rank = 0;
 #pragma unroll 4
-            for (int j = 0; j < m; ++j) { const float sj = S.cand_s[qi][j]; const int kj = S.cand_k[qi][j]; rank += (sj > s_me || (sj == s_me && kj < k_me)) ? 1 : 0; }
-            if (me < m && rank < r) atomicOr(&mrow[qi * 512 + (k_me >> 5)], 1u << (k_me & 31));
-        }
-    }
-    __syncthreads();
-    for (int i = tid; i < 16 * nw; i += NT) { const int qi = i & 15, wd = i >> 4; mask[(size_t)qi * ldm + (size_t)wd * ldw] = mrow[qi * 512 + wd]; }
+            for (int j = 0; j < m; ++j) { const float sj = cand_s[qi * CAND_CAP + j]; const int kj = cand_k[qi * CAND_CAP + j]; rank += (sj > s_me || (sj == s_me && kj < k_me)) ? 1 : 0; }
+            if (me < m && rank < r) { const int kk = k_me & 31; atomicOr(&mrow[qi * MROW_LD + (k_me >> 5)], 1u << (8 * ((kk >> 2) & 3) + 4 * (kk >> 4) + (kk & 3))); }
+        }
+    }
+    __syncthreads();
+    for (int i = tid; i < 16 * nw; i += NT) {
+        const int qi = i & 15, wd = i >> 4;
+        if (S.ovf[qi]) continue;
+        const unsigned wl = mrow[qi * MROW_LD + wd];
+        unsigned x = wl & 0x0f0f0f0fu, y = (wl >> 4) & 0x0f0f0f0fu;
+        x = (x | (x >> 4)) & 0x00ff00ffu; y = (y | (y >> 4)) & 0x00ff00ffu;
+        x = (x | (x >> 8)) & 0x0000ffffu; y = (y | (y >> 8)) & 0x0000ffffu;
+        mask[(size_t)qi * ldm + (size_t)wd * ldw] = x | (y << 16);
+    }
     __syncthreads();
     if (tid == 0) {
-        unsigned* fl = (unsigned*)(p.ws + WS_REDO) + (size_t)blockIdx.x * REDO_LD;
-        unsigned n = fl[0];
-        for (int qi = 0; qi < 16; ++qi) if (S.ovf[qi] && n + 1 < (unsigned)REDO_LD) { fl[1 + n] = (unsigned)(row0 + qi); ++n; }
-        fl[0] = n;
+        unsigned* rq = (unsigned*)(p.ws + WS_RQ);
+        for (int qi = 0; qi < 16; ++qi) if (S.ovf[qi]) {
+            const unsigned idx = __hip_atomic_fetch_add(rq, 1u, __ATOMIC_RELAXED, __HIP_MEMORY_SCOPE_AGENT);
+            if (idx < (unsigned)RQ_CAP) __hip_atomic_store(rq + RQ_ITEMS + idx, (unsigned)(row0 + qi) + 1u, __ATOMIC_RELAXED, __HIP_MEMORY_SCOPE_AGENT);
+        }
+        asm volatile("s_waitcnt vmcnt(0)" ::: "memory");
     }
 }
 
@@ -851,6 +886,14 @@
                 h16x8 kf[NQF];
 #pragma unroll
                 for (int s = 0; s < NQF; ++s) { const int ch = (MODE == 1) ? (4 * cmap + 2 * s + hh) : (2 * s + hh); kf[s] = *(const h16x8*)(kp + ((ch ^ ksw) << 4)); }
+                u32x4 mk4h[NQ][2];
+#pragma unroll
+                for (int nq = 0; nq < NQ; ++nq)
+#pragma unroll
+                    for (int s2 = 0; s2 < 2; ++s2) {
+                        mk4h[nq][s2] = (u32x4){0xffffffffu, 0xffffffffu, 0xffffffffu, 0xffffffffu};
+                        if (MODE == 0) mk4h[nq][s2] = lut[(mw[nq][u] >> (16 * s2)) & 0xffu];
+                    }
 #pragma unroll
                 for (int nq = 0; nq < NQ; ++nq) {
                     f32x16 S;
@@ -868,8 +911,7 @@
 #pragma unroll
                     for (int s2 = 0; s2 < 2; ++s2) {
                         u32x4 pk;
-                        u32x4 mk4 = {0xffffffffu, 0xffffffffu, 0xffffffffu, 0xffffffffu};
-                        if (MODE == 0) mk4 = lut[(mw[nq][u] >> (16 * s2)) & 0xffu];
+                        const u32x4 mk4 = mk4h[nq][s2];
 #pragma unroll
                         for (int e = 0; e < 4; ++e) {
                             unsigned v = pkbf(S[8 * s2 + 2 * e], S[8 * s2 + 2 * e + 1]);
@@ -1024,29 +1066,76 @@
 
 __device__ void phase2(const Params& p, unsigned char* smem) {
     const float lam = diff_lambda_of(p);
-    constexpr int N_SP = 1024, N_BS = 128, N_CS = 128, N_SS = 128, N_CP = 512;
-    constexpr int N_ALL = N_SP + N_BS + N_CS + N_SS + N_CP;
-    ZIGZAG_LOOP(N_ALL) {
-        int it = pos_;
+    constexpr int N_SP = 1024, N_BS = 128, N_SS = 128, N_CS = 128, N_CP = 512;
+    constexpr int N_SMALL = N_BS + N_SS + N_CS + N_CP;
+    const int G = gridDim.x;
+    unsigned* tk = (unsigned*)(p.ws + WS_RQ) + 192;
+    volatile int* tslot = (volatile int*)(smem + SMEM_BYTES - 32);
+#pragma unroll 1
+    for (int step = 0;; ++step) {
+        int it;
+        if (step * G < N_SP) {
+            it = (step & 1) ? (step + 1) * G - 1 - (int)blockIdx.x : step * G + (int)blockIdx.x;
+            if (it >= N_SP) continue;
+        } else {
+            __syncthreads();
+            if (threadIdx.x == 0) *tslot = (int)__hip_atomic_fetch_add(tk, 1u, __ATOMIC_RELAXED, __HIP_MEMORY_SCOPE_AGENT);
+            __syncthreads();
+            const int t = __builtin_amdgcn_readfirstlane(*tslot);
+            if (t >= N_SMALL) break;
+            it = N_SP + t;
+        }
         {
-            const int ss = it - (N_SP + N_BS + N_CS);
+            const int ss = it - (N_SP + N_BS);
             const int su = it < N_SP ? it : ((ss >= 0 && ss < N_SS) ? 1024 + ss : -1);
             if (su >= 0) { select_unit(p, smem, su); continue; }
         }
         it -= N_SP;
         if (it < N_BS) { unit_b_sample(p, smem, it >> 2, it & 3, lam); continue; }
-        it -= N_BS;
+        it -= N_BS + N_SS;
         if (it < N_CS) { unit_c_sample(p, smem, it >> 2, it & 3); continue; }
-        it -= N_CS + N_SS;
+        it -= N_CS;
         unit_c_prompt(p, smem, it >> 2, it & 3);
     }
     {
+        unsigned* rq = (unsigned*)(p.ws + WS_RQ);
+        volatile int* slot = (volatile int*)(smem + SMEM_BYTES - 32);
         __syncthreads();
-        const unsigned* fl = (const unsigned*)(p.ws + WS_REDO) + (size_t)blockIdx.x * REDO_LD;
-        const unsigned n = __builtin_amdgcn_readfirstlane((int)__hip_atomic_load(fl, __ATOMIC_RELAXED, __HIP_MEMORY_SCOPE_AGENT));
-        for (unsigned i = 0; i < n; ++i) {
-            const int row = __builtin_amdgcn_readfirstlane((int)__hip_atomic_load(fl + 1 + i, __ATOMIC_RELAXED, __HIP_MEMORY_SCOPE_AGENT));
+        if (threadIdx.x == 0) { asm volatile("s_waitcnt vmcnt(0)" ::: "memory"); __hip_atomic_fetch_add(rq + 128, 1u, __ATOMIC_RELAXED, __HIP_MEMORY_SCOPE_AGENT); }
+#pragma unroll 1
+        for (;;) {
+            if (threadIdx.x == 0) {
+                int row = -1;
+                for (unsigned sp = 0;; ++sp) {
+                    const unsigned hd = __hip_atomic_load(rq + 64, __ATOMIC_RELAXED, __HIP_MEMORY_SCOPE_AGENT);
+                    const unsigned tl = __hip_atomic_load(rq, __ATOMIC_RELAXED, __HIP_MEMORY_SCOPE_AGENT);
+                    if (hd < tl) {
+                        const unsigned my = __hip_atomic_fetch_add(rq + 64, 1u, __ATOMIC_RELAXED, __HIP_MEMORY_SCOPE_AGENT);
+                        for (unsigned sp2 = 0;; ++sp2) {
+                            const unsigned it = my < (unsigned)RQ_CAP ? __hip_atomic_load(rq + RQ_ITEMS + my, __ATOMIC_RELAXED, __HIP_MEMORY_SCOPE_AGENT) : 0u;
+                            if (it != 0u) { row = (int)it - 1; break; }
+                            if (__hip_atomic_load(rq + 128, __ATOMIC_RELAXED, __HIP_MEMORY_SCOPE_AGENT) >= gridDim.x &&
+                                __hip_atomic_load(rq, __ATOMIC_RELAXED, __HIP_MEMORY_SCOPE_AGENT) <= my) break;
+                            __builtin_amdgcn_s_sleep(4);
+                            if (sp2 > (1u << 22)) break;
+                        }
+                        if (row >= 0) break;
+                        continue;
+                    }
+                    if (__hip_atomic_load(rq + 128, __ATOMIC_RELAXED, __HIP_MEMORY_SCOPE_AGENT) >= gridDim.x) {
+                        __builtin_amdgcn_fence(__ATOMIC_ACQUIRE, "agent");
+                        if (__hip_atomic_load(rq + 64, __ATOMIC_RELAXED, __HIP_MEMORY_SCOPE_AGENT) >= __hip_atomic_load(rq, __ATOMIC_RELAXED, __HIP_MEMORY_SCOPE_AGENT)) break;
+                    }
+                    __builtin_amdgcn_s_sleep(16);
+                    if (sp > (1u << 22)) break;
+                }
+                *slot = row;
+            }
+            __syncthreads();
+            const int row = __builtin_amdgcn_readfirstlane(*slot);
+            if (row < 0) break;
             select_item(p, smem, row);
+            __syncthreads();
         }
     }
 }
@@ -1058,7 +1147,19 @@
         const int i = (G == 512 && i0 >= 256) ? 8 * (95 - (i0 >> 3)) + (i0 & 7) : i0;
         { const int g = 63 - (i >> 3), head = i & 7; unit_a_prompt(p, smem, g, head); }
         { const int r = 511 - i, g = 127 - (r >> 2), head = r & 3; unit_b_prompt(p, smem, g, head, lam); }
-        if (i >= 256) { const int s = i - 256; unit_a_sample(p, smem, s >> 3, s & 7); }
+    }
+    {
+        unsigned* tk = (unsigned*)(p.ws + WS_RQ) + 200;
+        volatile int* tslot = (volatile int*)(smem + SMEM_BYTES - 32);
+#pragma unroll 1
+        for (;;) {
+            __syncthreads();
+            if (threadIdx.x == 0) *tslot = (int)__hip_atomic_fetch_add(tk, 1u, __ATOMIC_RELAXED, __HIP_MEMORY_SCOPE_AGENT);
+            __syncthreads();
+            const int t = __builtin_amdgcn_readfirstlane(*tslot);
+            if (t >= 256) break;
+            unit_a_sample(p, smem, t >> 3, t & 7);
+        }
     }
 }
 
@@ -1082,18 +1183,53 @@
     }
 }
 
-constexpr int SMEM_BYTES = 80 * 1024;
-
-__device__ __forceinline__ void grid_barrier(unsigned* cnt, unsigned target) {
+
+constexpr int XB_TMO = 128, XB_TOP = 3328, XB_TOPGEN = 3392;
+__device__ __forceinline__ int xb_xcnt(unsigned j) { return 256 + 64 * (int)j; }
+__device__ __forceinline__ int xb_xsub(unsigned j) { return 1280 + 64 * (int)j; }
+__device__ __forceinline__ int xb_xgen(unsigned j) { return 2304 + 64 * (int)j; }
+__device__ __forceinline__ unsigned xb_ld(unsigned* q) { return __hip_atomic_load(q, __ATOMIC_RELAXED, __HIP_MEMORY_SCOPE_AGENT); }
+__device__ __forceinline__ unsigned xb_add(unsigned* q, unsigned v) { return __hip_atomic_fetch_add(q, v, __ATOMIC_RELAXED, __HIP_MEMORY_SCOPE_AGENT); }
+__device__ __forceinline__ unsigned xb_xcc_id() { return (unsigned)__builtin_amdgcn_s_getreg((3 << 11) | 20) & 0xFu; }
+#define XB_SPIN(cond, bar) do { unsigned sp_ = 0; while (cond) { __builtin_amdgcn_s_sleep(1); \
+    if ((++sp_ & 255u) == 0u) { if (xb_ld(&(bar)[XB_TMO])) break; if (sp_ > (1u << 20)) { atomicAdd(&(bar)[XB_TMO], 1u); break; } } } } while (0)
+__device__ __forceinline__ void xcd_barrier(unsigned* bar, unsigned x, volatile unsigned* st) {
     asm volatile("s_waitcnt vmcnt(0)" ::: "memory");
     __syncthreads();
     if (threadIdx.x == 0) {
-        __builtin_amdgcn_fence(__ATOMIC_RELEASE, "agent");
-        asm volatile("s_waitcnt vmcnt(0)" ::: "memory");
-        __hip_atomic_fetch_add(cnt, 1u, __ATOMIC_RELAXED, __HIP_MEMORY_SCOPE_AGENT);
-        while (__hip_atomic_load(cnt, __ATOMIC_RELAXED, __HIP_MEMORY_SCOPE_AGENT) < target) __builtin_amdgcn_s_sleep(2);
-        __builtin_amdgcn_fence(__ATOMIC_ACQUIRE, "agent");
-        asm volatile("s_waitcnt vmcnt(0)" ::: "memory");
+        __builtin_amdgcn_s_waitcnt(0);
+        unsigned nloc = st[0], nx = st[1];
+        if (nloc == 0u) {
+            const unsigned G = gridDim.x;
+            unsigned sum, cnt, mine, sp = 0u;
+            for (;;) {
+                sum = 0u; cnt = 0u; mine = 0u;
+#pragma unroll
+                for (unsigned j = 0; j < 16; ++j) { const unsigned c = xb_ld(&bar[xb_xcnt(j)]); sum += c; cnt += (c > 0u) ? 1u : 0u; mine = (j == x) ? c : mine; }
+                if (sum == G) break;
+                __builtin_amdgcn_s_sleep(1);
+                if ((++sp & 255u) == 0u) { if (xb_ld(&bar[XB_TMO])) break; if (sp > (1u << 20)) { atomicAdd(&bar[XB_TMO], 1u); break; } }
+            }
+            nloc = mine > 0u ? mine : 1u; nx = cnt > 0u ? cnt : 1u;
+            st[0] = nloc; st[1] = nx;
+        }
+        const unsigned old = xb_add(&bar[xb_xsub(x)], 1u);
+        const unsigned gen = old / nloc;
+        if (old + 1u == (gen + 1u) * nloc) {
+            __builtin_amdgcn_fence(__ATOMIC_RELEASE, "agent");
+            asm volatile("s_waitcnt vmcnt(0)" ::: "memory");
+            const unsigned og = xb_add(&bar[XB_TOP], 1u);
+            const unsigned tg = og / nx;
+            if (og + 1u == (tg + 1u) * nx) xb_add(&bar[XB_TOPGEN], 1u);
+            else XB_SPIN(xb_ld(&bar[XB_TOPGEN]) == tg, bar);
+            __builtin_amdgcn_fence(__ATOMIC_ACQUIRE, "agent");
+            xb_add(&bar[xb_xgen(x)], 1u);
+            asm volatile("s_waitcnt vmcnt(0)" ::: "memory");
+        } else {
+            XB_SPIN(xb_ld(&bar[xb_xgen(x)]) == gen, bar);
+            __builtin_amdgcn_fence(__ATOMIC_ACQUIRE, "agent");
+            asm volatile("s_waitcnt vmcnt(0)" ::: "memory");
+        }
     }
     __syncthreads();
 }
@@ -1101,8 +1237,13 @@
 __global__ void __launch_bounds__(NT, 2) fwd_kernel(Params p) {
     __shared__ __attribute__((aligned(16))) unsigned char smem[SMEM_BYTES];
     static_assert(ATT_LDS <= SMEM_BYTES && sizeof(SmemDsa) <= SMEM_BYTES && sizeof(SelSm) <= SMEM_BYTES && CS_LD * 128 * 4 <= SMEM_BYTES, "smem");
-    unsigned nbar = 0;
-#define SEAM() grid_barrier((unsigned*)(p.ws + WS_CTL) + 48, ++nbar * gridDim.x)
+    unsigned* xbar = (unsigned*)(p.ws + WS_XBAR);
+    volatile unsigned* xst = (volatile unsigned*)(smem + SMEM_BYTES - 16);
+    static_assert(ATT_LDS <= SMEM_BYTES - 32 && sizeof(SmemDsa) <= SMEM_BYTES - 32 && sizeof(SelSm) <= SMEM_BYTES - 32 && CS_LD * 128 * 4 <= SMEM_BYTES - 32, "barrier words, redo slot");
+    const unsigned xcc = xb_xcc_id();
+    if (threadIdx.x == 0) { xst[0] = 0u; xst[1] = 0u; (void)xb_add(&xbar[xb_xcnt(xcc)], 1u); }
+    __syncthreads();
+#define SEAM() xcd_barrier(xbar, xcc, xst)
     phase0(p, smem);
     if (p.ph_lo > 0) cg::this_grid().sync(); else SEAM();
     phase1(p, smem); SEAM();
@@ -1125,7 +1266,7 @@
         if (ws_size < WS_END) fprintf(stderr, "kernel_launch: workspace too small: %zu < %zu\n", ws_size, (size_t)WS_END);
     }
     if (ws_size < WS_END) return;
-    (void)hipMemsetAsync((unsigned char*)d_ws + WS_CTL, 0, 256 + (size_t)2048 * REDO_LD * 4, stream);
+    (void)hipMemsetAsync((unsigned char*)d_ws + WS_CTL, 0, 256 + WS_ZSPAN, stream);
     Params p{};
     for (int i = 0; i < 27; ++i) p.in[i] = (const float*)d_in[i];
     p.out = (float*)d_out; p.ws = (unsigned char*)d_ws;
```

After: 1.298 ms. -18.6%, faster.
